# Optimization experiments

Measured on AMD Instinct MI355X. Metric: run time of the kernel, lower is better.

Reference implementation:

```python
"""Hybrid decoder trunk: DEPTH post-norm (DeepNorm) layers, each with a parallel-head-group token mixer
(differential attention | MoBA block-sparse attention | DSA indexer-sparse MLA attention) sharing one
combined input projection and one output projection, followed by a squared-ReLU MLP.

Inputs : x (BATCH, SEQ, D_MODEL) float32 plus learned parameters (per-layer ones stacked on a leading DEPTH axis).
Output : (BATCH, SEQ, D_MODEL) float32.
"""
import math
import jax, jax.numpy as jnp
from jax import lax
import numpy as np

D_MODEL = 4096
BATCH = 2
SEQ = 4096
DEPTH = 2

HEAD_DIM = 128
DIFF_HEADS = 6
DIFF_DV = 2 * HEAD_DIM
MOBA_HEADS = 10
DSA_HEADS = 10
MIX_WIDTH = DIFF_HEADS * DIFF_DV + MOBA_HEADS * HEAD_DIM + DSA_HEADS * HEAD_DIM
MOBA_BLOCK = 256
MOBA_TOPK = 3
MOBA_Q_CHUNK = 32
DSA_TOPK = 256
KV_LATENT = 512
IDX_HEADS = 32
IDX_DIM = 64
DSA_Q_CHUNK = 128
DENSE_Q_BLOCK = 128
NUM_BUCKETS = 32
MAX_DISTANCE = 128
N_BIAS_COLS = 2 * DIFF_HEADS + MOBA_HEADS + DSA_HEADS
D_FF = 4 * D_MODEL
ALPHA = (2.0 * DEPTH) ** 0.25
BETA = (8.0 * DEPTH) ** -0.25
LN_EPS = 1e-5
RMS_EPS = 1e-5
NEG_INF = -1e30
IN_SIZES = (2 * DIFF_HEADS * HEAD_DIM,
            2 * DIFF_HEADS * HEAD_DIM,
            DIFF_HEADS * DIFF_DV,
            MOBA_HEADS * HEAD_DIM,
            MOBA_HEADS * HEAD_DIM,
            MOBA_HEADS * HEAD_DIM,
            DSA_HEADS * HEAD_DIM,
            KV_LATENT,
            IDX_HEADS * IDX_DIM,
            IDX_DIM,
            IDX_HEADS)
D_IN = sum(IN_SIZES)


def _layer_norm(x, g, b):
    xf = x.astype(jnp.float32)
    mu = jnp.mean(xf, axis=-1, keepdims=True)
    var = jnp.mean(jnp.square(xf - mu), axis=-1, keepdims=True)
    y = (xf - mu) * lax.rsqrt(var + LN_EPS)
    return (y * g.astype(jnp.float32) + b.astype(jnp.float32)).astype(x.dtype)


def _standardize(x):
    xf = x.astype(jnp.float32)
    mu = jnp.mean(xf, axis=-1, keepdims=True)
    var = jnp.mean(jnp.square(xf - mu), axis=-1, keepdims=True)
    return ((xf - mu) * lax.rsqrt(var + LN_EPS)).astype(x.dtype)


def _rms_norm(x, g):
    xf = x.astype(jnp.float32)
    y = xf * lax.rsqrt(jnp.mean(jnp.square(xf), axis=-1, keepdims=True) + RMS_EPS)
    return (y * g.astype(jnp.float32)).astype(x.dtype)


def _t5_bucket(dist):
    """Causal T5 relative-position bucket of distance t - s (negative distances clipped to 0)."""
    n = jnp.maximum(dist, 0)
    max_exact = NUM_BUCKETS // 2
    nf = jnp.maximum(n, 1).astype(jnp.float32)
    large = max_exact + (jnp.log(nf / max_exact) / math.log(MAX_DISTANCE / max_exact)
                         * (NUM_BUCKETS - max_exact)).astype(jnp.int32)
    large = jnp.minimum(large, NUM_BUCKETS - 1)
    return jnp.where(n < max_exact, n, large)


def diff_attention(q, k, v, lam_vecs, subln_g, tab, lambda_init):
    """q,k: (B,T,H,2,d); v: (B,T,H,2d); tab: (NUM_BUCKETS, H*2). Returns (B,T,H*2d)."""
    B, T = q.shape[0], q.shape[1]
    qh = q.transpose(0, 2, 3, 1, 4)
    kh = k.transpose(0, 2, 3, 1, 4)
    vh = v.transpose(0, 2, 1, 3)
    lv = lam_vecs.astype(jnp.float32)
    lam = jnp.exp(jnp.sum(lv[0] * lv[1])) - jnp.exp(jnp.sum(lv[2] * lv[3])) + lambda_init
    key_pos = jnp.arange(T)
    scale = HEAD_DIM ** -0.5

    def block(i):
        q0 = i * DENSE_Q_BLOCK
        qb = lax.dynamic_slice_in_dim(qh, q0, DENSE_Q_BLOCK, axis=3)
        s = jnp.einsum('bhmqd,bhmkd->bhmqk', qb, kh).astype(jnp.float32) * scale
        dist = (q0 + jnp.arange(DENSE_Q_BLOCK))[:, None] - key_pos[None, :]
        bias = tab[_t5_bucket(dist)].reshape(DENSE_Q_BLOCK, T, DIFF_HEADS, 2).transpose(2, 3, 0, 1)
        s = jnp.where(dist >= 0, s + bias.astype(jnp.float32), NEG_INF)
        p = jax.nn.softmax(s, axis=-1)
        a = p[:, :, 0] - lam * p[:, :, 1]
        return jnp.einsum('bhqk,bhkd->bhqd', a.astype(vh.dtype), vh)

    o = lax.map(block, jnp.arange(T // DENSE_Q_BLOCK))
    o = o.transpose(1, 0, 3, 2, 4).reshape(B, T, DIFF_HEADS, DIFF_DV)
    o = _rms_norm(o, subln_g) * (1.0 - lambda_init)
    return o.reshape(B, T, DIFF_HEADS * DIFF_DV)


def moba_attention(q, k, v, tab):
    """q,k,v: (B,T,H,d); tab: (NUM_BUCKETS, H). Returns (B,T,H*d)."""
    B, T, H, d = q.shape
    nb = max(-(-T // MOBA_BLOCK), MOBA_TOPK)
    Lp = nb * MOBA_BLOCK
    pad = ((0, 0), (0, 0), (0, Lp - T), (0, 0))
    qh = q.transpose(0, 2, 1, 3)
    kh = jnp.pad(k.transpose(0, 2, 1, 3), pad)
    vh = jnp.pad(v.transpose(0, 2, 1, 3), pad)
    k_blocks = kh.reshape(B, H, nb, MOBA_BLOCK, d)
    v_blocks = vh.reshape(B, H, nb, MOBA_BLOCK, d)
    k_mean = jnp.mean(k_blocks.astype(jnp.float32), axis=3)
    bi = jnp.arange(B)[:, None, None, None]
    hi = jnp.arange(H)[None, :, None, None]
    hi5 = jnp.arange(H)[None, :, None, None, None]
    tab_t = tab.T
    scale = d ** -0.5

    def chunk(i):
        q0 = i * MOBA_Q_CHUNK
        t = q0 + jnp.arange(MOBA_Q_CHUNK)
        own = q0 // MOBA_BLOCK
        qc = lax.dynamic_slice_in_dim(qh, q0, MOBA_Q_CHUNK, axis=2)
        gate = jnp.einsum('bhqd,bhnd->bhqn', qc.astype(jnp.float32), k_mean)
        gate = jnp.where(jnp.arange(nb) < own, gate, NEG_INF)
        _, sel = lax.top_k(gate, MOBA_TOPK)
        valid = jnp.arange(MOBA_TOPK) < own
        ks = k_blocks[bi, hi, sel]
        vs = v_blocks[bi, hi, sel]
        s_sel = jnp.einsum('bhqd,bhqnkd->bhqnk', qc, ks).astype(jnp.float32) * scale
        pos_sel = sel[..., None] * MOBA_BLOCK + jnp.arange(MOBA_BLOCK)
        bias_sel = tab_t[hi5, _t5_bucket(t[None, None, :, None, None] - pos_sel)]
        s_sel = jnp.where(valid[:, None], s_sel + bias_sel.astype(jnp.float32), NEG_INF)
        k_own = lax.dynamic_slice_in_dim(kh, own * MOBA_BLOCK, MOBA_BLOCK, axis=2)
        v_own = lax.dynamic_slice_in_dim(vh, own * MOBA_BLOCK, MOBA_BLOCK, axis=2)
        s_own = jnp.einsum('bhqd,bhkd->bhqk', qc, k_own).astype(jnp.float32) * scale
        dist_own = t[:, None] - (own * MOBA_BLOCK + jnp.arange(MOBA_BLOCK))[None, :]
        bias_own = tab[_t5_bucket(dist_own)].transpose(2, 0, 1)
        s_own = jnp.where(dist_own >= 0, s_own + bias_own.astype(jnp.float32), NEG_INF)
        logits = jnp.concatenate([s_sel.reshape(B, H, MOBA_Q_CHUNK, MOBA_TOPK * MOBA_BLOCK), s_own], axis=-1)
        p = jax.nn.softmax(logits, axis=-1).astype(v.dtype)
        p_sel = p[..., :MOBA_TOPK * MOBA_BLOCK].reshape(B, H, MOBA_Q_CHUNK, MOBA_TOPK, MOBA_BLOCK)
        p_own = p[..., MOBA_TOPK * MOBA_BLOCK:]
        return (jnp.einsum('bhqnk,bhqnkd->bhqd', p_sel, vs)
                + jnp.einsum('bhqk,bhkd->bhqd', p_own, v_own))

    o = lax.map(chunk, jnp.arange(T // MOBA_Q_CHUNK))
    return o.transpose(1, 0, 3, 2, 4).reshape(B, T, H * d)


def dsa_attention(q, c_kv, q_idx, k_idx, w_idx, w_uk, w_uv, tab):
    """q: (B,T,H,d); c_kv: (B,T,C) latent; q_idx: (B,T,HI,dI); k_idx: (B,T,dI); w_idx: (B,T,HI);
    w_uk, w_uv: (H,C,d); tab: (NUM_BUCKETS, H). Returns (B,T,H*d)."""
    B, T, H, d = q.shape
    n_top = min(DSA_TOPK, T // 4)
    key_pos = jnp.arange(T)
    bi = jnp.arange(B)[:, None, None]
    scale = d ** -0.5

    def chunk(i):
        q0 = i * DSA_Q_CHUNK
        t = q0 + jnp.arange(DSA_Q_CHUNK)
        qi = lax.dynamic_slice_in_dim(q_idx, q0, DSA_Q_CHUNK, axis=1)
        wi = lax.dynamic_slice_in_dim(w_idx, q0, DSA_Q_CHUNK, axis=1)
        qc = lax.dynamic_slice_in_dim(q, q0, DSA_Q_CHUNK, axis=1)
        rel = jax.nn.relu(jnp.einsum('bqhe,bse->bqhs', qi, k_idx).astype(jnp.float32) * IDX_DIM ** -0.5)
        score = jnp.einsum('bqhs,bqh->bqs', rel, wi.astype(jnp.float32))
        score = jnp.where(key_pos[None, :] <= t[:, None], score, NEG_INF)
        _, sel = lax.top_k(score, n_top)
        valid = jnp.arange(n_top)[None, :] < (t + 1)[:, None]
        c_sel = c_kv[bi, sel]
        q_lat = jnp.einsum('bqhd,hcd->bqhc', qc, w_uk)
        s = jnp.einsum('bqhc,bqkc->bhqk', q_lat, c_sel).astype(jnp.float32) * scale
        bias = tab[_t5_bucket(t[None, :, None] - sel)].transpose(0, 3, 1, 2)
        s = jnp.where(valid, s + bias.astype(jnp.float32), NEG_INF)
        p = jax.nn.softmax(s, axis=-1).astype(c_kv.dtype)
        o_lat = jnp.einsum('bhqk,bqkc->bqhc', p, c_sel)
        return jnp.einsum('bqhc,hcd->bqhd', o_lat, w_uv)

    o = lax.map(chunk, jnp.arange(T // DSA_Q_CHUNK))
    return o.transpose(1, 0, 2, 3, 4).reshape(B, T, H * d)


def hybrid_layer(x, rel_bias, w_in, diff_lambda, diff_subln_g, kv_norm_g, w_uk, w_uv, w_o,
                 ln1_g, ln1_b, w_up, w_down, ln2_g, ln2_b, layer_idx):
    B, T, _ = x.shape
    proj = x @ w_in
    offs = np.cumsum(IN_SIZES)[:-1].tolist()
    dq, dk, dv, mq, mk, mv, cq, ckv, iq, ik, iw = jnp.split(proj, offs, axis=-1)
    lambda_init = 0.8 - 0.6 * math.exp(-0.3 * layer_idx)
    c0 = 2 * DIFF_HEADS
    c1 = c0 + MOBA_HEADS
    y_diff = diff_attention(dq.reshape(B, T, DIFF_HEADS, 2, HEAD_DIM),
                            dk.reshape(B, T, DIFF_HEADS, 2, HEAD_DIM),
                            dv.reshape(B, T, DIFF_HEADS, DIFF_DV),
                            diff_lambda, diff_subln_g, rel_bias[:, :c0], lambda_init)
    y_moba = moba_attention(mq.reshape(B, T, MOBA_HEADS, HEAD_DIM),
                            mk.reshape(B, T, MOBA_HEADS, HEAD_DIM),
                            mv.reshape(B, T, MOBA_HEADS, HEAD_DIM), rel_bias[:, c0:c1])
    y_dsa = dsa_attention(cq.reshape(B, T, DSA_HEADS, HEAD_DIM), _rms_norm(ckv, kv_norm_g),
                          iq.reshape(B, T, IDX_HEADS, IDX_DIM), _standardize(ik),
                          iw * IDX_HEADS ** -0.5, w_uk, w_uv, rel_bias[:, c1:])
    y = jnp.concatenate([y_diff, y_moba, y_dsa], axis=-1) @ w_o
    x = _layer_norm(ALPHA * x + y, ln1_g, ln1_b)
    h = jax.nn.relu(x @ w_up)
    x = _layer_norm(ALPHA * x + (h * h) @ w_down, ln2_g, ln2_b)
    return x


def setup_inputs(seed: int = 0) -> dict:
    key = jax.random.key(seed)
    ks = jax.random.split(key, 17)
    f32 = jnp.float32
    nrm = lambda k, shape: jax.random.normal(k, shape, f32)
    return {
        'x': nrm(ks[0], (BATCH, SEQ, D_MODEL)),
        'ln_emb_g': 1.0 + 0.02 * nrm(ks[1], (D_MODEL,)),
        'ln_emb_b': 0.02 * nrm(ks[2], (D_MODEL,)),
        'rel_bias': 0.2 * nrm(ks[3], (NUM_BUCKETS, N_BIAS_COLS)),
        'w_in': nrm(ks[4], (DEPTH, D_MODEL, D_IN)) * D_MODEL ** -0.5,
        'diff_lambda': 0.1 * nrm(ks[5], (DEPTH, 4, HEAD_DIM)),
        'diff_subln_g': 1.0 + 0.02 * nrm(ks[6], (DEPTH, DIFF_DV)),
        'kv_norm_g': 1.0 + 0.02 * nrm(ks[7], (DEPTH, KV_LATENT)),
        'w_uk': nrm(ks[8], (DEPTH, DSA_HEADS, KV_LATENT, HEAD_DIM)) * KV_LATENT ** -0.5,
        'w_uv': nrm(ks[9], (DEPTH, DSA_HEADS, KV_LATENT, HEAD_DIM)) * KV_LATENT ** -0.5,
        'w_o': nrm(ks[10], (DEPTH, MIX_WIDTH, D_MODEL)) * (MIX_WIDTH ** -0.5 * BETA),
        'ln1_g': 1.0 + 0.02 * nrm(ks[11], (DEPTH, D_MODEL)),
        'ln1_b': 0.02 * nrm(ks[12], (DEPTH, D_MODEL)),
        'w_up': nrm(ks[13], (DEPTH, D_MODEL, D_FF)) * D_MODEL ** -0.5,
        'w_down': nrm(ks[14], (DEPTH, D_FF, D_MODEL)) * (D_FF ** -0.5 * BETA),
        'ln2_g': 1.0 + 0.02 * nrm(ks[15], (DEPTH, D_MODEL)),
        'ln2_b': 0.02 * nrm(ks[16], (DEPTH, D_MODEL)),
    }


def reference(x, ln_emb_g, ln_emb_b, rel_bias, w_in, diff_lambda, diff_subln_g, kv_norm_g,
              w_uk, w_uv, w_o, ln1_g, ln1_b, w_up, w_down, ln2_g, ln2_b):
    h = _layer_norm(x, ln_emb_g, ln_emb_b)
    for l in range(DEPTH):
        h = hybrid_layer(h, rel_bias, w_in[l], diff_lambda[l], diff_subln_g[l], kv_norm_g[l],
                         w_uk[l], w_uv[l], w_o[l], ln1_g[l], ln1_b[l], w_up[l], w_down[l],
                         ln2_g[l], ln2_b[l], l)
    return h
```

## Files before the change

kernel.hip:

```cpp
#include <hip/hip_runtime.h>
#include <cstdio>
#include <cstdint>
#include <cmath>
namespace pg8 {
#define PG8_LAS __attribute__((address_space(3)))
typedef unsigned short bf16_t;
typedef short bf16x8 __attribute__((ext_vector_type(8)));
typedef float f32x4 __attribute__((ext_vector_type(4)));
typedef unsigned u32x4 __attribute__((ext_vector_type(4)));
constexpr int BM = 256, BK = 64, HALF = 128, HTB = HALF * BK * 2  , STAGE_BYTES = 8 * HTB, NXCD = 8, WGM = 8;

__host__ __device__ __forceinline__ int lds_byte(int r, int c) { const int st = (r >> 4) * 2 + (c >> 5), rr = r & 15, cc = c & 31, ob = rr * 64 + cc * 2; return st * 1024 + (ob ^ (((ob >> 9) & 1) << 5)); }
__host__ __device__ __forceinline__ void stage_rc(int b, int& R, int& C) { const int st = b / 1024, sb = b % 1024, swz = sb ^ (((sb >> 9) & 1) << 5); R = (st >> 1) * 16 + swz / 64; C = (st & 1) * 32 + (swz % 64) / 2; }
__host__ __device__ __forceinline__ int perm32(int rho) { const int n = rho >> 4, i = rho & 15; return 8 * (i >> 2) + 4 * n + (i & 3); }

struct Unit { int pm, pn; };
struct Gemm { const bf16_t* A; const bf16_t* Bt; int M, N, K; };

struct StaticOrder {
    int nM, nN, nwg, G, c;
    __host__ __device__ void init(int M, int N, int G_, int c_) { nM = M / BM; nN = N / BM; nwg = nM * nN; G = G_; c = c_; }
    __host__ __device__ bool next(int i, Unit& u) const {
        const long L = (long)i * G + c; if (L >= nwg) return false;
        int wgid = (int)L; { const int q = nwg / NXCD, r = nwg % NXCD, xcd = wgid % NXCD, off = wgid / NXCD; wgid = (xcd < r ? xcd * (q + 1) : r * (q + 1) + (xcd - r) * q) + off; }
        const int nig = WGM * nN, gid = wgid / nig, fm = gid * WGM, gsz = (nM - fm) < WGM ? (nM - fm) : WGM;
        u.pm = fm + ((wgid % nig) % gsz); u.pn = (wgid % nig) / gsz; return true;
    }
    __device__ __forceinline__ void a_ready(const Unit&) const {}
    __device__ __forceinline__ void done(const Unit&) const {}
};


__device__ __forceinline__ unsigned cvt_pk_bf16(float lo, float hi) { unsigned r; asm volatile("v_cvt_pk_bf16_f32 %0, %1, %2" : "=v"(r) : "v"(lo), "v"(hi)); return r; }
template <int ACT> struct EpiBf16 {
    static constexpr bool PERM = true, AFTER_DRAIN = false;
    bf16_t* O; int ldc;
    __device__ __forceinline__ void operator()(const f32x4 (&acc)[2][2][4][2], const Unit& u, int wr, int wc, int fr, int fq) const {
        const int row0 = u.pm * BM + wr * 64 + fr, col0 = u.pn * BM + wc * 32 + 8 * fq;
#pragma unroll
        for (int ai = 0; ai < 2; ++ai)
#pragma unroll
            for (int m = 0; m < 4; ++m) { bf16_t* rowp = O + (size_t)(row0 + ai * HALF + m * 16) * ldc + col0;
#pragma unroll
                for (int bj = 0; bj < 2; ++bj) { f32x4 v0 = acc[ai][bj][m][0], v1 = acc[ai][bj][m][1];
                    if (ACT == 1) {
#pragma unroll
                        for (int j = 0; j < 4; ++j) { const float a = fmaxf(v0[j], 0.f), b = fmaxf(v1[j], 0.f); v0[j] = a * a; v1[j] = b * b; } }
                    u32x4 w; w.x = cvt_pk_bf16(v0[0], v0[1]); w.y = cvt_pk_bf16(v0[2], v0[3]); w.z = cvt_pk_bf16(v1[0], v1[1]); w.w = cvt_pk_bf16(v1[2], v1[3]);
                    *(u32x4*)(rowp + bj * HALF) = w; } }
    }
};
struct EpiResBf16 {
    static constexpr bool PERM = true, AFTER_DRAIN = false;
    bf16_t* C; const bf16_t* R; int ldc; float alpha;
    __device__ __forceinline__ void operator()(const f32x4 (&acc)[2][2][4][2], const Unit& u, int wr, int wc, int fr, int fq) const {
        const int row0 = u.pm * BM + wr * 64 + fr, col0 = u.pn * BM + wc * 32 + 8 * fq;
#pragma unroll
        for (int ai = 0; ai < 2; ++ai)
#pragma unroll
            for (int m = 0; m < 4; ++m) { const size_t off = (size_t)(row0 + ai * HALF + m * 16) * ldc + col0;
#pragma unroll
                for (int bj = 0; bj < 2; ++bj) { const u32x4 rv = *(const u32x4*)(R + off + bj * HALF); const f32x4 v0 = acc[ai][bj][m][0], v1 = acc[ai][bj][m][1];
#define PG8_BL(w) __builtin_bit_cast(float, (w) << 16)
#define PG8_BH(w) __builtin_bit_cast(float, (w) & 0xffff0000u)
                    u32x4 w; w.x = cvt_pk_bf16(PG8_BL(rv.x) * alpha + v0[0], PG8_BH(rv.x) * alpha + v0[1]); w.y = cvt_pk_bf16(PG8_BL(rv.y) * alpha + v0[2], PG8_BH(rv.y) * alpha + v0[3]);
                    w.z = cvt_pk_bf16(PG8_BL(rv.z) * alpha + v1[0], PG8_BH(rv.z) * alpha + v1[1]); w.w = cvt_pk_bf16(PG8_BL(rv.w) * alpha + v1[2], PG8_BH(rv.w) * alpha + v1[3]);
#undef PG8_BL
#undef PG8_BH
                    *(u32x4*)(C + off + bj * HALF) = w; } }
    }
};

template <class Epi, class Sched, bool ALIGN_EPI = false, bool SP2 = false>
__device__ __forceinline__ void gemm_phase(PG8_LAS unsigned char* lds, const Gemm g, const Sched& S, const Epi& E) {
    int tid_ = threadIdx.x; asm volatile("" : "+v"(tid_));
    const int tid = tid_, wid = __builtin_amdgcn_readfirstlane(tid >> 6), lane = tid & 63, wr = wid >> 2, wc = wid & 3, fr = lane & 15, fq = lane >> 4;
    const int K = g.K, nt = K / BK;
    unsigned voffA[2], voffB[2];
#pragma unroll
    for (int i = 0; i < 2; ++i) { int R, C; stage_rc(tid * 16 + i * 8192, R, C); const int Rb = Epi::PERM ? ((R & ~31) + perm32(R & 31)) : R;
        voffA[i] = (unsigned)(R * K + C) * 2u; voffB[i] = (unsigned)(Rb * K + C) * 2u; }
    const size_t kstep = (size_t)(BK * 2);
    const size_t hstep = (size_t)HALF * K * 2;
    const size_t tstep = 2 * hstep;
    const unsigned ldsw = (unsigned)wid * 1024u;
    const int aoff = lds_byte(wr * 64 + fr, fq * 8), boff = lds_byte(wc * 32 + fr, fq * 8);
#define PG8_SA(b, h) (((b) * 2 + (h)) * HTB)
#define PG8_SB(b, h) ((4 + (b) * 2 + (h)) * HTB)
#define PG8_STAGE(bufoff, gbase, voff) do { _Pragma("unroll") for (int _i = 0; _i < 2; ++_i) \
        __builtin_amdgcn_global_load_lds((const unsigned*)((const char*)(gbase) + (voff)[_i]), (PG8_LAS unsigned*)(lds + (bufoff) + ldsw + _i * 8192), 16, 0, 0); } while (0)
#define PG8_LDA(dst, b, h) do { _Pragma("unroll") for (int m = 0; m < 4; ++m) _Pragma("unroll") for (int k = 0; k < 2; ++k) dst[m][k] = *(const PG8_LAS bf16x8*)(lds + PG8_SA(b, h) + aoff + m * 2048 + k * 1024); } while (0)
#define PG8_LDB(dst, b, h) do { _Pragma("unroll") for (int n = 0; n < 2; ++n) _Pragma("unroll") for (int k = 0; k < 2; ++k) dst[n][k] = *(const PG8_LAS bf16x8*)(lds + PG8_SB(b, h) + boff + n * 2048 + k * 1024); } while (0)
#define PG8_MMA(ai, bj, At, Bt) do { __builtin_amdgcn_s_setprio(1); _Pragma("unroll") for (int m = 0; m < 4; ++m) _Pragma("unroll") for (int n = 0; n < 2; ++n) _Pragma("unroll") for (int k = 0; k < 2; ++k) \
        acc[ai][bj][m][n] = __builtin_amdgcn_mfma_f32_16x16x32_bf16(Bt[n][k], At[m][k], acc[ai][bj][m][n], 0, 0, 0); __builtin_amdgcn_s_setprio(0); } while (0)
#define PG8_WAIT_V(n) asm volatile("s_waitcnt vmcnt(" #n ")" ::: "memory")
#define PG8_WAIT_L(n) asm volatile("s_waitcnt lgkmcnt(" #n ")" ::: "memory")
#define PG8_BAR __builtin_amdgcn_s_barrier()
#define PG8_SCHED __builtin_amdgcn_sched_barrier(0)
    Unit cur, nxt; int ui = 0;
    if (!S.next(0, cur)) return;
    f32x4 acc[2][2][4][2];
#pragma unroll
    for (int a = 0; a < 2; ++a)
#pragma unroll
        for (int b = 0; b < 2; ++b)
#pragma unroll
            for (int m = 0; m < 4; ++m)
#pragma unroll
                for (int n = 0; n < 2; ++n) acc[a][b][m][n] = (f32x4){0.f, 0.f, 0.f, 0.f};
    bf16x8 At[4][2], B0[2][2], B1[2][2];
    const char* cA = (const char*)g.A + (size_t)cur.pm * tstep; const char* cB = (const char*)g.Bt + (size_t)cur.pn * tstep;
    S.a_ready(cur);
    if constexpr (SP2) {
        PG8_STAGE(PG8_SB(0, 0), cB, voffB); PG8_STAGE(PG8_SB(0, 1), cB + hstep, voffB); PG8_STAGE(PG8_SA(0, 0), cA, voffA); PG8_STAGE(PG8_SA(0, 1), cA + hstep, voffA);
        if (wr == 1) PG8_BAR;
        PG8_WAIT_V(2); PG8_BAR;
        PG8_STAGE(PG8_SB(1, 0), cB + kstep, voffB); PG8_STAGE(PG8_SA(1, 0), cA + kstep, voffA); PG8_STAGE(PG8_SB(1, 1), cB + hstep + kstep, voffB);
        PG8_WAIT_V(6); PG8_BAR;
    } else {
        PG8_STAGE(PG8_SB(0, 0), cB, voffB); PG8_STAGE(PG8_SA(0, 0), cA, voffA); PG8_STAGE(PG8_SB(0, 1), cB + hstep, voffB); PG8_STAGE(PG8_SA(0, 1), cA + hstep, voffA);
        if (wr == 1) PG8_BAR;
        PG8_WAIT_V(4); PG8_BAR;
        PG8_STAGE(PG8_SB(1, 0), cB + kstep, voffB); PG8_STAGE(PG8_SA(1, 0), cA + kstep, voffA); PG8_STAGE(PG8_SB(1, 1), cB + hstep + kstep, voffB);
        PG8_WAIT_V(6); PG8_BAR;
    }
    for (;;) {
        const bool has_next = S.next(ui + 1, nxt);
        const char* nA = has_next ? (const char*)g.A + (size_t)nxt.pm * tstep : cA; const char* nB = has_next ? (const char*)g.Bt + (size_t)nxt.pn * tstep : cB;
        for (int t = 0; t < nt; t += 2) {
            const bool last = (t == nt - 2);
            const char* a1 = cA + (size_t)(t + 1) * kstep;
            const char* a2 = last ? nA : cA + (size_t)(t + 2) * kstep; const char* b2 = last ? nB : cB + (size_t)(t + 2) * kstep;
            const char* a3 = a2 + kstep; const char* b3 = b2 + kstep;
            if (last && has_next) S.a_ready(nxt);
            if constexpr (SP2) {
            PG8_LDB(B0, 0, 0); PG8_LDB(B1, 0, 1); PG8_SCHED; PG8_LDA(At, 0, 0); PG8_STAGE(PG8_SA(1, 1), a1 + hstep, voffA);
            PG8_WAIT_V(8); PG8_WAIT_L(0); PG8_BAR; PG8_MMA(0, 0, At, B0); PG8_MMA(0, 1, At, B1); PG8_BAR; PG8_SCHED;
            PG8_LDA(At, 0, 1); PG8_STAGE(PG8_SB(0, 0), b2, voffB); PG8_STAGE(PG8_SB(0, 1), b2 + hstep, voffB); PG8_STAGE(PG8_SA(0, 0), a2, voffA);
            PG8_WAIT_V(8); PG8_WAIT_L(0); PG8_BAR; PG8_MMA(1, 0, At, B0); PG8_MMA(1, 1, At, B1); PG8_BAR; PG8_SCHED;
            PG8_LDB(B0, 1, 0); PG8_LDB(B1, 1, 1); PG8_SCHED; PG8_LDA(At, 1, 0); PG8_STAGE(PG8_SA(0, 1), a2 + hstep, voffA);
            PG8_WAIT_V(8); PG8_WAIT_L(0); PG8_BAR; PG8_MMA(0, 0, At, B0); PG8_MMA(0, 1, At, B1); PG8_BAR; PG8_SCHED;
            PG8_LDA(At, 1, 1); PG8_STAGE(PG8_SB(1, 0), b3, voffB); PG8_STAGE(PG8_SB(1, 1), b3 + hstep, voffB); PG8_STAGE(PG8_SA(1, 0), a3, voffA);
            PG8_WAIT_V(8); PG8_WAIT_L(0); PG8_BAR; PG8_MMA(1, 0, At, B0); PG8_MMA(1, 1, At, B1); PG8_BAR; PG8_SCHED;
            } else {
            PG8_LDB(B0, 0, 0); PG8_SCHED; PG8_LDA(At, 0, 0); PG8_STAGE(PG8_SA(1, 1), a1 + hstep, voffA);
            PG8_WAIT_L(8); PG8_BAR; PG8_WAIT_L(0); PG8_MMA(0, 0, At, B0); PG8_BAR; PG8_SCHED;
            PG8_LDB(B1, 0, 1); PG8_STAGE(PG8_SB(0, 0), b2, voffB);
            PG8_BAR; PG8_WAIT_L(0); PG8_MMA(0, 1, At, B1); PG8_BAR;
            PG8_LDA(At, 0, 1); PG8_STAGE(PG8_SA(0, 0), a2, voffA);
            PG8_BAR; PG8_WAIT_L(0); PG8_MMA(1, 0, At, B0); PG8_BAR; PG8_SCHED;
            PG8_STAGE(PG8_SB(0, 1), b2 + hstep, voffB);
            PG8_WAIT_V(6); PG8_BAR; PG8_MMA(1, 1, At, B1); PG8_BAR;
            PG8_LDB(B0, 1, 0); PG8_SCHED; PG8_LDA(At, 1, 0); PG8_STAGE(PG8_SA(0, 1), a2 + hstep, voffA);
            PG8_WAIT_L(8); PG8_BAR; PG8_WAIT_L(0); PG8_MMA(0, 0, At, B0); PG8_BAR; PG8_SCHED;
            PG8_LDB(B1, 1, 1); PG8_STAGE(PG8_SB(1, 0), b3, voffB);
            PG8_BAR; PG8_WAIT_L(0); PG8_MMA(0, 1, At, B1); PG8_BAR;
            PG8_LDA(At, 1, 1); PG8_STAGE(PG8_SA(1, 0), a3, voffA);
            PG8_BAR; PG8_WAIT_L(0); PG8_MMA(1, 0, At, B0); PG8_BAR; PG8_SCHED;
            PG8_STAGE(PG8_SB(1, 1), b3 + hstep, voffB);
            PG8_WAIT_V(6); PG8_BAR; PG8_MMA(1, 1, At, B1); PG8_BAR;
            }
        }
        if constexpr (ALIGN_EPI) { if (wr == 0) PG8_BAR; }
        if constexpr (!Epi::AFTER_DRAIN) { E(acc, cur, wr, wc, fr, fq); S.done(cur); }
        if (!has_next) break;
#pragma unroll
        for (int a = 0; a < 2; ++a)
#pragma unroll
            for (int b = 0; b < 2; ++b)
#pragma unroll
                for (int m = 0; m < 4; ++m)
#pragma unroll
                    for (int n = 0; n < 2; ++n) acc[a][b][m][n] = (f32x4){0.f, 0.f, 0.f, 0.f};
        cur = nxt; cA = nA; cB = nB; ++ui;
        if constexpr (ALIGN_EPI) { if (wr == 1) PG8_BAR; }
    }
    PG8_WAIT_V(0);
    if constexpr (!ALIGN_EPI) { if (wr == 0) PG8_BAR; }
    PG8_BAR;
    if constexpr (Epi::AFTER_DRAIN) { E.fused(acc, cur, wr, wc, fr, fq, lds, wid, lane); S.done(cur); }
#undef PG8_SA
#undef PG8_SB
#undef PG8_STAGE
#undef PG8_LDA
#undef PG8_LDB
#undef PG8_MMA
#undef PG8_WAIT_V
#undef PG8_WAIT_L
#undef PG8_BAR
#undef PG8_SCHED
}
}


#ifndef PG8_SP2
#define PG8_SP2 true
#endif
#ifndef PG8_ALIGN
#define PG8_ALIGN true
#endif
constexpr int NB = 2, T = 4096, DM = 4096, M = NB * T, DEPTH = 2, HD = 128;
constexpr int DIFF_H = 6, MOBA_H = 10, DSA_H = 10, KVL = 512, IDX_H = 32, IDX_D = 64, DFF = 16384, DIN = 12384, DINM = 12288, NTAIL = 96;
constexpr int O_DQ = 0, O_DK = 1536, O_DV = 3072, O_MQ = 4608, O_MK = 5888, O_MV = 7168, O_CQ = 8448, O_CKV = 9728, O_IQ = 10240, O_IK = 12288, O_IW = 12352;
constexpr float ALPHA = 1.4142135623730951f;
constexpr float LN_EPS = 1e-5f, RMS_EPS = 1e-5f, NEG_INF = -1e30f;
constexpr float SCALE = 0.08838834764831845f;
constexpr int NWAVES = 8;

constexpr size_t MiB = 1u << 20;
constexpr size_t WS_CTL = 0, CTL_ZERO_BYTES = 1 * MiB;
constexpr size_t SZ_WIN = 97 * MiB, SZ_WO = 32 * MiB, SZ_WUP = 128 * MiB, SZ_WDN = 128 * MiB, SZ_WL = SZ_WIN + SZ_WO + SZ_WUP + SZ_WDN;
constexpr size_t WS_W = 1 * MiB;
constexpr size_t WS_WUK = WS_W + 2 * SZ_WL;
constexpr size_t WS_WUVT = WS_WUK + 3 * MiB;
constexpr size_t WS_H = WS_WUVT + 3 * MiB;
constexpr size_t WS_XN = WS_H + 128 * MiB;
constexpr size_t WS_PROJ = WS_XN + 64 * MiB;
constexpr size_t WS_TAIL = WS_PROJ + 192 * MiB;
constexpr size_t WS_Y = WS_TAIL + 3 * MiB;
constexpr size_t WS_Z = WS_Y + 64 * MiB;
constexpr size_t WS_HID = WS_Z + 128 * MiB;
constexpr size_t WS_QLAT = WS_HID + 256 * MiB;
constexpr size_t WS_OLAT = WS_QLAT + 80 * MiB;
constexpr size_t WS_DIFFO = WS_OLAT + 80 * MiB;
constexpr size_t WS_CKVN = WS_DIFFO + 48 * MiB;
constexpr size_t WS_KI = WS_CKVN + 8 * MiB;
constexpr size_t WS_WI = WS_KI + 1 * MiB;
constexpr size_t WS_KMEAN = WS_WI + 1 * MiB;
constexpr size_t WS_MMASK = WS_KMEAN + 1 * MiB;
constexpr size_t WS_SEL = WS_MMASK + 1 * MiB;
constexpr size_t WS_END = WS_SEL + 4 * MiB;
static_assert(WS_END <= (size_t)2047 * MiB, "d_ws map must fit 4x the largest tensor (2048 MiB)");
constexpr int CW_TMO = 0, CW_CODE = 1;
constexpr int CW_BAR = 4096;
constexpr int MAX_LAUNCHES = 40;

constexpr int RING_OFF = 0, RING_BYTES = 159744;
constexpr int LDSCTL_OFF = RING_BYTES, MISC_OFF = LDSCTL_OFF + 320;
constexpr int LDS_BYTES = 163840;
static_assert(MISC_OFF + 128 <= LDS_BYTES, "LDS map");

#define GAS __attribute__((address_space(1)))
#define LAS __attribute__((address_space(3)))
typedef unsigned short bf16;
typedef unsigned v4u __attribute__((ext_vector_type(4)));
typedef unsigned v2u __attribute__((ext_vector_type(2)));
typedef float f32x4 __attribute__((ext_vector_type(4)));
typedef float f32x16 __attribute__((ext_vector_type(16)));
typedef short bf16x8 __attribute__((ext_vector_type(8)));
typedef short s16x4 __attribute__((ext_vector_type(4)));
typedef GAS unsigned gu32;
typedef GAS unsigned long long gu64;
#define RLX_AGENT __ATOMIC_RELAXED, __HIP_MEMORY_SCOPE_AGENT
#define LDS_WAIT() asm volatile("s_waitcnt lgkmcnt(0)" ::: "memory")
#define VM_WAIT() asm volatile("s_waitcnt vmcnt(0)" ::: "memory")
__device__ __forceinline__ unsigned f2bf(float f) { unsigned u = __builtin_bit_cast(unsigned, f); return (u + 0x7fffu + ((u >> 16) & 1u)) >> 16; }
__device__ __forceinline__ unsigned pk2(float lo, float hi) { return f2bf(lo) | (f2bf(hi) << 16); }
__device__ __forceinline__ float bf2f(unsigned short b) { return __builtin_bit_cast(float, (unsigned)b << 16); }
__device__ __forceinline__ float bflo(unsigned w) { return __builtin_bit_cast(float, w << 16); }
__device__ __forceinline__ float bfhi(unsigned w) { return __builtin_bit_cast(float, w & 0xffff0000u); }

__constant__ unsigned char c_bucket[128] = {0, 1, 2, 3, 4, 5, 6, 7, 8, 9, 10, 11, 12, 13, 14, 15, 16, 16, 16, 17, 17, 18, 18, 18, 19, 19, 19, 20, 20, 20, 20, 21, 21, 21, 21, 22, 22, 22, 22, 22, 23, 23, 23, 23, 23, 23, 24, 24, 24, 24, 24, 24, 25, 25, 25, 25, 25, 25, 25, 26, 26, 26, 26, 26, 26, 26, 26, 27, 27, 27, 27, 27, 27, 27, 27, 27, 27, 28, 28, 28, 28, 28, 28, 28, 28, 28, 28, 29, 29, 29, 29, 29, 29, 29, 29, 29, 29, 29, 29, 30, 30, 30, 30, 30, 30, 30, 30, 30, 30, 30, 30, 30, 30, 31, 31, 31, 31, 31, 31, 31, 31, 31, 31, 31, 31, 31, 31, 31};
__device__ __forceinline__ int bucket(int dist) { return dist < 0 ? 0 : (dist > 127 ? 31 : (int)c_bucket[dist]); }


#define XB_TMO      128
#define XB_XCNT(j)  (256  + 64 * (j))
#define XB_XSUB(j)  (1280 + 64 * (j))
#define XB_XGEN(j)  (2304 + 64 * (j))
#define XB_TOP      3328
#define XB_TOPGEN   3392
#define XCD_BAR_WORDS 3456
#define XB_SPIN_CAP (1u << 18)

__device__ __forceinline__ unsigned xb_ld(unsigned* p)              { return __hip_atomic_load(p, __ATOMIC_RELAXED, __HIP_MEMORY_SCOPE_AGENT); }
__device__ __forceinline__ unsigned xb_add(unsigned* p, unsigned v) { return __hip_atomic_fetch_add(p, v, __ATOMIC_RELAXED, __HIP_MEMORY_SCOPE_AGENT); }
__device__ __forceinline__ unsigned xb_xcc_id() { return (unsigned)__builtin_amdgcn_s_getreg((3 << 11) | 20) & 0xFu; }
#define XB_SPIN(cond, bar) do { unsigned _sp = 0; while (cond) { __builtin_amdgcn_s_sleep(1); \
    if ((++_sp & 255u) == 0u) { if (xb_ld(&(bar)[XB_TMO])) break; if (_sp > XB_SPIN_CAP) { atomicAdd(&(bar)[XB_TMO], 1u); break; } } } } while (0)

struct XcdBarrier {
    unsigned* bar; unsigned x;
    volatile LAS unsigned* st;
};

__device__ __forceinline__ XcdBarrier xcd_barrier_post(unsigned* bar, volatile LAS unsigned* st) {
    XcdBarrier b; b.bar = bar; b.x = xb_xcc_id(); b.st = st;
    if (threadIdx.x == 0) (void)xb_add(&bar[XB_XCNT(b.x)], 1u);
    return b;
}
__device__ __forceinline__ void xcd_barrier_complete(unsigned* bar, unsigned x, unsigned& nloc, unsigned& nx) {
    const unsigned G = gridDim.x * gridDim.y * gridDim.z;
    unsigned sum, cnt, mine, sp = 0u;
    for (;;) {
        sum = 0u; cnt = 0u; mine = 0u;
#pragma unroll
        for (unsigned j = 0; j < 16; ++j) { const unsigned c = xb_ld(&bar[XB_XCNT(j)]); sum += c; cnt += (c > 0u) ? 1u : 0u; mine = (j == x) ? c : mine; }
        if (sum == G) break;
        __builtin_amdgcn_s_sleep(1);
        if ((++sp & 255u) == 0u) { if (xb_ld(&bar[XB_TMO])) break; if (sp > XB_SPIN_CAP) { atomicAdd(&bar[XB_TMO], 1u); break; } }
    }
    nloc = mine > 0u ? mine : 1u; nx = cnt > 0u ? cnt : 1u;
}

__device__ __forceinline__ void xcd_barrier(const XcdBarrier& b) {
    asm volatile("s_waitcnt vmcnt(0)" ::: "memory");
    __syncthreads();
    if (threadIdx.x == 0) {
        unsigned* bar = b.bar;
        __builtin_amdgcn_s_waitcnt(0);
        unsigned nloc = b.st[0], nx = b.st[1];
        if (nloc == 0u) { xcd_barrier_complete(bar, b.x, nloc, nx); b.st[0] = nloc; b.st[1] = nx; }
        const unsigned old = xb_add(&bar[XB_XSUB(b.x)], 1u);
        const unsigned gen = old / nloc;
        if (old + 1u == (gen + 1u) * nloc) {
            __builtin_amdgcn_fence(__ATOMIC_RELEASE, "agent");
            asm volatile("s_waitcnt vmcnt(0)" ::: "memory");
            const unsigned og = xb_add(&bar[XB_TOP], 1u);
            const unsigned tg = og / nx;
            if (og + 1u == (tg + 1u) * nx) xb_add(&bar[XB_TOPGEN], 1u);
            else XB_SPIN(xb_ld(&bar[XB_TOPGEN]) == tg, bar);
            __builtin_amdgcn_fence(__ATOMIC_ACQUIRE, "agent");
            xb_add(&bar[XB_XGEN(b.x)], 1u);
            asm volatile("s_waitcnt vmcnt(0)" ::: "memory");
        } else {
            XB_SPIN(xb_ld(&bar[XB_XGEN(b.x)]) == gen, bar);
            __builtin_amdgcn_fence(__ATOMIC_ACQUIRE, "agent");
            asm volatile("s_waitcnt vmcnt(0)" ::: "memory");
        }
    }
    __syncthreads();
}


struct Frame {
    LAS unsigned char* lds;
    volatile LAS unsigned* MISC;
    gu32* ctl;
    int tid, lane, wave;
    int vcu, G;
    unsigned char* ws;
    const float* in[17];
    float* out;
};
__device__ __forceinline__ float wave_sum(float v) {
#pragma unroll
    for (int o = 1; o < 64; o <<= 1) v += __shfl_xor(v, o);
    return v;
}
__device__ __forceinline__ void p0_transpose_item(const float* W, int K, int N, bf16* WT, int row_off, LAS float* scr, int item, int lane) {
    const int nblk = N / 32, kb = item / nblk, nb = item % nblk, k0 = 64 * kb, n0 = 32 * nb;
    float wv[32];
#pragma unroll
    for (int i = 0; i < 32; ++i) wv[i] = __builtin_nontemporal_load(W + (size_t)(k0 + 2 * i + (lane >> 5)) * N + n0 + (lane & 31));
#pragma unroll
    for (int i = 0; i < 32; ++i) scr[(2 * i + (lane >> 5)) * 33 + (lane & 31)] = wv[i];
    LDS_WAIT(); asm volatile("" ::: "memory");
    const int c = lane & 7;
#pragma unroll
    for (int j = 0; j < 4; ++j) { const int n = (lane >> 3) + 8 * j; const LAS float* s = scr + (8 * c) * 33 + n;
        v4u o; o.x = pk2(s[0 * 33], s[1 * 33]); o.y = pk2(s[2 * 33], s[3 * 33]); o.z = pk2(s[4 * 33], s[5 * 33]); o.w = pk2(s[6 * 33], s[7 * 33]);
        __builtin_nontemporal_store(o, (GAS v4u*)(WT + (size_t)(row_off + n0 + n) * K + k0 + 8 * c)); }
    LDS_WAIT(); asm volatile("" ::: "memory");
}
template <bool IN_BF16>
__device__ __forceinline__ void ln_row(int lane, const void* zrow, const float* g, const float* b, float* hrow, bf16* xrow) {
    f32x4 v[16]; float s = 0.f;
    if (IN_BF16) { const GAS v2u* zr = (const GAS v2u*)zrow + lane;
#pragma unroll
        for (int j = 0; j < 16; ++j) { const v2u w = zr[64 * j]; v[j] = (f32x4){bflo(w.x), bfhi(w.x), bflo(w.y), bfhi(w.y)}; s += (v[j].x + v[j].y) + (v[j].z + v[j].w); } }
    else { const GAS f32x4* zr = (const GAS f32x4*)zrow + lane;
#pragma unroll
        for (int j = 0; j < 16; ++j) { v[j] = zr[64 * j]; s += (v[j].x + v[j].y) + (v[j].z + v[j].w); } }
    const float mean = wave_sum(s) * (1.f / DM); float s2 = 0.f;
#pragma unroll
    for (int j = 0; j < 16; ++j) { v[j] = v[j] - mean; s2 += (v[j].x * v[j].x + v[j].y * v[j].y) + (v[j].z * v[j].z + v[j].w * v[j].w); }
    const float rstd = 1.f / sqrtf(wave_sum(s2) * (1.f / DM) + LN_EPS);
    const GAS f32x4* gr = (const GAS f32x4*)g + lane; const GAS f32x4* br = (const GAS f32x4*)b + lane;
#pragma unroll
    for (int j = 0; j < 16; ++j) { const f32x4 o = v[j] * rstd * gr[64 * j] + br[64 * j];
        if (hrow) ((GAS f32x4*)hrow + lane)[64 * j] = o;
        if (xrow) ((GAS unsigned long long*)xrow + lane)[64 * j] = (unsigned long long)pk2(o.x, o.y) | ((unsigned long long)pk2(o.z, o.w) << 32); }
}
__device__ __forceinline__ bf16* w_layer(Frame& F, int l, int which) {
    const size_t o = WS_W + (size_t)l * SZ_WL + (which == 0 ? 0 : which == 1 ? SZ_WIN : which == 2 ? SZ_WIN + SZ_WO : SZ_WIN + SZ_WO + SZ_WUP);
    return (bf16*)(F.ws + o);
}
__device__ __forceinline__ void p0_prologue(Frame& F) {
    int lane = F.lane; asm volatile("" : "+v"(lane));
    LAS float* scr = (LAS float*)(F.lds + RING_OFF + F.wave * 16384);
    const int gw = F.vcu * NWAVES + F.wave, NGW = F.G * NWAVES;
    constexpr int I_IN = (DM / 64) * (DIN / 32), I_O = (DM / 64) * (DM / 32), I_UP = (DM / 64) * (DFF / 32), I_DN = (DFF / 64) * (DM / 32), I_UV = (KVL / 64) * (HD / 32) * DSA_H;
    constexpr int PER_L = I_IN + I_O + I_UP + I_DN + I_UV, NITEMS = DEPTH * PER_L;
    for (int it = gw; it < NITEMS; it += NGW) {
        const int l = it / PER_L; int r = it - l * PER_L;
        if (r < I_IN) { p0_transpose_item(F.in[4] + (size_t)l * DM * DIN, DM, DIN, w_layer(F, l, 0), 0, scr, r, lane); continue; } r -= I_IN;
        if (r < I_O) { p0_transpose_item(F.in[10] + (size_t)l * DM * DM, DM, DM, w_layer(F, l, 1), 0, scr, r, lane); continue; } r -= I_O;
        if (r < I_UP) { p0_transpose_item(F.in[13] + (size_t)l * DM * DFF, DM, DFF, w_layer(F, l, 2), 0, scr, r, lane); continue; } r -= I_UP;
        if (r < I_DN) { p0_transpose_item(F.in[14] + (size_t)l * DFF * DM, DFF, DM, w_layer(F, l, 3), 0, scr, r, lane); continue; } r -= I_DN;
        { const int h = r / ((KVL / 64) * (HD / 32)), rr = r % ((KVL / 64) * (HD / 32));
          p0_transpose_item(F.in[9] + ((size_t)l * DSA_H + h) * KVL * HD, KVL, HD, (bf16*)(F.ws + WS_WUVT) + ((size_t)l * DSA_H + h) * HD * KVL, 0, scr, rr, lane); }
    }
    { const GAS f32x4* src = (const GAS f32x4*)F.in[8]; GAS v2u* dst = (GAS v2u*)(F.ws + WS_WUK); const int n4 = DEPTH * DSA_H * KVL * HD / 4;
      for (int i = gw * 64 + lane; i < n4; i += NGW * 64) { const f32x4 v = src[i]; v2u o; o.x = pk2(v.x, v.y); o.y = pk2(v.z, v.w); dst[i] = o; } }
    for (int m = gw; m < M; m += NGW) ln_row<false>(lane, F.in[0] + (size_t)m * DM, F.in[1], F.in[2], nullptr, (bf16*)(F.ws + WS_XN) + (size_t)m * DM);
}
__device__ __forceinline__ void tail_phase(Frame& F, const bf16* XN, const bf16* WT, float* TAIL) {
    LAS float* part = (LAS float*)(F.lds + RING_OFF);
    int lane = F.lane; asm volatile("" : "+v"(lane));
    const int w = F.wave, fr = lane & 15, fq = lane >> 4;
    for (int unit = F.vcu; unit < M / 32; unit += F.G) {
        const int m0 = unit * 32;
        f32x4 acc[2][6];
#pragma unroll
        for (int i = 0; i < 2; ++i)
#pragma unroll
            for (int j = 0; j < 6; ++j) acc[i][j] = (f32x4){0.f, 0.f, 0.f, 0.f};
        const bf16* ap = XN + (size_t)(m0 + fr) * DM + w * 512 + 8 * fq; const bf16* bp = WT + (size_t)fr * DM + w * 512 + 8 * fq;
#pragma unroll 4
        for (int ks = 0; ks < 16; ++ks) {
            bf16x8 a[2], b[6];
#pragma unroll
            for (int i = 0; i < 2; ++i) a[i] = *(const GAS bf16x8*)(ap + (size_t)i * 16 * DM + ks * 32);
#pragma unroll
            for (int j = 0; j < 6; ++j) b[j] = *(const GAS bf16x8*)(bp + (size_t)j * 16 * DM + ks * 32);
#pragma unroll
            for (int i = 0; i < 2; ++i)
#pragma unroll
                for (int j = 0; j < 6; ++j) acc[i][j] = __builtin_amdgcn_mfma_f32_16x16x32_bf16(a[i], b[j], acc[i][j], 0, 0, 0);
        }
#pragma unroll
        for (int i = 0; i < 2; ++i)
#pragma unroll
            for (int j = 0; j < 6; ++j)
#pragma unroll
                for (int r = 0; r < 4; ++r) part[(w * 32 + i * 16 + fq * 4 + r) * 96 + j * 16 + fr] = acc[i][j][r];
        __syncthreads();
        for (int o = F.tid; o < 32 * 96; o += NWAVES * 64) { float s = 0.f;
#pragma unroll
            for (int ww = 0; ww < 8; ++ww) s += part[ww * 32 * 96 + o];
            TAIL[(size_t)m0 * 96 + o] = s; }
        __syncthreads();
    }
}
__device__ __forceinline__ void ln_phase(Frame& F, const bf16* Z, const float* g, const float* b, float* Fout, bf16* Xout) {
    int lane = F.lane; asm volatile("" : "+v"(lane));
    const int gw = F.vcu * NWAVES + F.wave, NGW = F.G * NWAVES;
    for (int m = gw; m < M; m += NGW) ln_row<true>(lane, Z + (size_t)m * DM, g, b, Fout ? Fout + (size_t)m * DM : nullptr, Xout ? Xout + (size_t)m * DM : nullptr);
}


namespace fa {
constexpr int NW = 8, QBLK = 32, KVBLK = 64, QB = NW * QBLK, D = 128;
constexpr int SHM_V = KVBLK * D * 2, SHM_K = KVBLK * D * 2;
constexpr int NSLOT = 3, SLOT = SHM_K + SHM_V;
constexpr int OFF_RING = 0, OFF_WS = OFF_RING + NSLOT * SLOT, OFF_BT = OFF_WS + NW * 64 * 4, BT_PAD = 96, BT_N = BT_PAD + 256, LDS_BYTES = OFF_BT + BT_N * 4;
constexpr float THR = 8.f;
#define KSWZ(row, colB) ((row) * 256 + ((colB) ^ (((row) & 7) << 4)))
#define SBAR() __builtin_amdgcn_sched_barrier(0)
__device__ __forceinline__ int v_st(int k, int c) { const int kk = (k & ~0xC) | ((k & 4) << 1) | ((k & 8) >> 1); return ((kk >> 3) * 4 + (c >> 5)) * 512 + ((kk & 7) * 32 + (c & 31)) * 2; }
__device__ __forceinline__ int v_rd_base(int lane) { return ((lane & 3) << 3) | (((lane >> 2) & 3) << 6) | (((lane >> 4) & 1) << 5) | (((lane >> 5) & 1) << 8); }
constexpr int v_rd_off(int d0, int ks, int half) { return d0 * 512 + ks * 4096 + half * 2048; }
__device__ __forceinline__ int crow(int r, int hi) { return (r & 3) + 8 * (r >> 2) + 4 * hi; }
__device__ __forceinline__ unsigned cvtpk(float lo, float hi) { unsigned r; asm volatile("v_cvt_pk_bf16_f32 %0, %1, %2" : "=v"(r) : "v"(lo), "v"(hi)); return r; }

__device__ __forceinline__ void bias_mask_tile(f32x16& p0, f32x16& p1, int dq, const LAS float* bt) {
    const float NEG = -__builtin_inff();
    const LAS float* b = bt + BT_PAD + dq - 59;
    float b0[16], b1[16];
#pragma unroll
    for (int r = 0; r < 16; ++r) { const int c = (r & 3) + 8 * (r >> 2); b0[r] = b[59 - c]; b1[r] = b[59 - c - 32]; }
#pragma unroll
    for (int r = 0; r < 16; ++r) {
        const int c = (r & 3) + 8 * (r >> 2);
        p0[r] = (dq - c) >= 0 ? p0[r] + b0[r] : NEG;
        p1[r] = (dq - c - 32) >= 0 ? p1[r] + b1[r] : NEG;
    }
}
__device__ __forceinline__ void partialSM(f32x16& p0, f32x16& p1, float& m_reg, float& alpha, float bc) {
    float pmax = p0[0];
#pragma unroll
    for (int r = 1; r < 16; ++r) pmax = fmaxf(pmax, p0[r]);
#pragma unroll
    for (int r = 0; r < 16; ++r) pmax = fmaxf(pmax, p1[r]);
    { auto rr = __builtin_amdgcn_permlane32_swap(__float_as_uint(pmax), __float_as_uint(pmax), false, false);
      pmax = fmaxf(__uint_as_float(rr[0]), __uint_as_float(rr[1])); }
    pmax += bc;
    constexpr float C2 = 1.4426950408889634f * SCALE;
    float mn;
    if (__builtin_expect(__all((pmax - m_reg) * SCALE <= THR), 1)) { mn = m_reg; alpha = 1.f; }
    else { mn = fmaxf(m_reg, pmax); alpha = __builtin_amdgcn_exp2f((m_reg - mn) * C2); m_reg = mn; }
    const float mnL = (bc - mn) * C2;
#pragma unroll
    for (int r = 0; r < 16; ++r) p0[r] = __builtin_amdgcn_exp2f(fmaf(p0[r], C2, mnL));
#pragma unroll
    for (int r = 0; r < 16; ++r) p1[r] = __builtin_amdgcn_exp2f(fmaf(p1[r], C2, mnL));
}
__device__ __forceinline__ void finishSM(f32x16& p0, f32x16& p1, float alpha, float& l_reg, bf16x8& pa0, bf16x8& pa1, bf16x8& pa2, bf16x8& pa3) {
    float ps = 0;
#pragma unroll
    for (int r = 0; r < 16; ++r) ps += p0[r];
#pragma unroll
    for (int r = 0; r < 16; ++r) ps += p1[r];
    { auto rr = __builtin_amdgcn_permlane32_swap(__float_as_uint(ps), __float_as_uint(ps), false, false);
      ps = __uint_as_float(rr[0]) + __uint_as_float(rr[1]); }
    l_reg = l_reg * alpha + ps;
#define PK4(P, B_, OUT) do { unsigned a0 = cvtpk(P[B_+0], P[B_+1]), a1 = cvtpk(P[B_+2], P[B_+3]);                          \
        unsigned b0 = cvtpk(P[B_+4], P[B_+5]), b1 = cvtpk(P[B_+6], P[B_+7]);                                             \
        auto r0 = __builtin_amdgcn_permlane32_swap(a0, b0, false, false); auto r1 = __builtin_amdgcn_permlane32_swap(a1, b1, false, false); \
        v4u w = {r0[0], r1[0], r0[1], r1[1]}; OUT = __builtin_bit_cast(bf16x8, w); } while (0)
    PK4(p0, 0, pa0); PK4(p0, 8, pa1); PK4(p1, 0, pa2); PK4(p1, 8, pa3);
#undef PK4
}
#define FA_RD128(dst, addr, off) asm volatile("ds_read_b128 %0, %1 offset:%2" : "=v"(dst) : "v"(addr), "i"(off) : "memory")
__device__ __forceinline__ void qkt(f32x16& p0, f32x16& p1, const LAS char* Kb, int r32, int hi, const bf16x8* qr) {
    p0 = f32x16{}; p1 = f32x16{};
    unsigned kb[4];
#pragma unroll
    for (int dd = 0; dd < 4; ++dd) kb[dd] = (unsigned)(size_t)(Kb + KSWZ(r32, (dd * 16 + hi * 8) * 2));
    bf16x8 a0[4], a1[4], c0[4], c1[4];
#pragma unroll
    for (int dd = 0; dd < 4; ++dd) { FA_RD128(a0[dd], kb[dd], 0); FA_RD128(a1[dd], kb[dd], 32 * 256); }
#pragma unroll
    for (int dd = 0; dd < 4; ++dd) { FA_RD128(c0[dd], kb[dd], 128); FA_RD128(c1[dd], kb[dd], 128 + 32 * 256); }
    asm volatile("s_waitcnt lgkmcnt(8)" ::: "memory"); SBAR();
#pragma unroll
    for (int dd = 0; dd < 4; ++dd) { p0 = __builtin_amdgcn_mfma_f32_32x32x16_bf16(a0[dd], qr[dd], p0, 0, 0, 0); p1 = __builtin_amdgcn_mfma_f32_32x32x16_bf16(a1[dd], qr[dd], p1, 0, 0, 0); }
    asm volatile("s_waitcnt lgkmcnt(0)" ::: "memory"); SBAR();
#pragma unroll
    for (int dd = 0; dd < 4; ++dd) { p0 = __builtin_amdgcn_mfma_f32_32x32x16_bf16(c0[dd], qr[4 + dd], p0, 0, 0, 0); p1 = __builtin_amdgcn_mfma_f32_32x32x16_bf16(c1[dd], qr[4 + dd], p1, 0, 0, 0); }
}
__device__ __forceinline__ void pv_tile(f32x16* o, int vb0, bf16x8 pa0, bf16x8 pa1, bf16x8 pa2, bf16x8 pa3) {
#define TRRD(dst, off) asm volatile("ds_read_b64_tr_b16 %0, %1 offset:%2" : "=&v"(dst) : "v"(vb0), "i"(off) : "memory")
#define PV_D0(d0) do { s16x4 l0, l1, l2, l3, h0, h1, h2, h3; constexpr int b_ = v_rd_off(d0, 0, 0);   \
        TRRD(l0, b_); TRRD(h0, b_ + 2048); TRRD(l1, b_ + 4096); TRRD(h1, b_ + 6144); TRRD(l2, b_ + 8192); TRRD(h2, b_ + 10240); TRRD(l3, b_ + 12288); TRRD(h3, b_ + 14336); \
        asm volatile("s_waitcnt lgkmcnt(0)" ::: "memory"); SBAR();   \
        o[d0] = __builtin_amdgcn_mfma_f32_32x32x16_bf16(pa0, (bf16x8){l0[0], l0[1], l0[2], l0[3], h0[0], h0[1], h0[2], h0[3]}, o[d0], 0, 0, 0);   \
        o[d0] = __builtin_amdgcn_mfma_f32_32x32x16_bf16(pa1, (bf16x8){l1[0], l1[1], l1[2], l1[3], h1[0], h1[1], h1[2], h1[3]}, o[d0], 0, 0, 0);   \
        o[d0] = __builtin_amdgcn_mfma_f32_32x32x16_bf16(pa2, (bf16x8){l2[0], l2[1], l2[2], l2[3], h2[0], h2[1], h2[2], h2[3]}, o[d0], 0, 0, 0);   \
        o[d0] = __builtin_amdgcn_mfma_f32_32x32x16_bf16(pa3, (bf16x8){l3[0], l3[1], l3[2], l3[3], h3[0], h3[1], h3[2], h3[3]}, o[d0], 0, 0, 0); } while (0)
    PV_D0(0); PV_D0(1); PV_D0(2); PV_D0(3);
#undef PV_D0
#undef TRRD
}

template <bool MOBA>
__device__ __forceinline__ void unit(LAS unsigned char* lds, const bf16* Q, const bf16* K, const bf16* V, bf16* O, int ldq, int ldk, int ldv, int ldo, int P0,
                                     const float* biascol, const unsigned* mmask, int mstride) {
    int tid_ = threadIdx.x; asm volatile("" : "+v"(tid_));
    const int tid = tid_, wid = __builtin_amdgcn_readfirstlane(tid >> 6), lane = tid & 63, r32 = lane & 31, hi = lane >> 5;
    LAS float* wsf = (LAS float*)(lds + OFF_WS) + wid * 64; LAS float* li_l = wsf; LAS float* al_l = wsf + 32;
    LAS float* bt = (LAS float*)(lds + OFF_BT);
    const float bfar = biascol[31 * 32] * (1.f / SCALE);
    const int NT = (P0 + QB) / KVBLK;
    const int qlo = P0 + wid * QBLK, qm = qlo + r32 - 4 * hi;
    const int own = P0 >> 8;
    unsigned mw = 0u; if (MOBA) mw = mmask[(size_t)(qlo + r32) * mstride];
    float m_reg = -1e30f, l_reg = 0.f; f32x16 o[4] = {};
    const int vrb = v_rd_base(lane);
    bf16x8 qr[8];
#pragma unroll
    for (int d0 = 0; d0 < 8; ++d0) qr[d0] = *(const GAS bf16x8*)(Q + (size_t)(qlo + r32) * ldq + d0 * 16 + hi * 8);
    int ksrc[2], vsrc[2];
#pragma unroll
    for (int jj = 0; jj < 2; ++jj) { const int j = 2 * wid + jj, row = 4 * j + (lane >> 4); ksrc[jj] = row * ldk + (((lane & 15) ^ (row & 7)) << 3);
        const int s = 2 * j + (lane >> 5), kk = (s >> 2) * 8 + ((lane & 31) >> 2), c = (s & 3) * 32 + (lane & 3) * 8, key = (kk & ~0xC) | ((kk & 4) << 1) | ((kk & 8) >> 1);
        vsrc[jj] = key * ldv + c; }
#define FA_ISSUE(t_) do { const int sl_ = (t_) % NSLOT; const bf16* kt_ = K + (size_t)((t_) * KVBLK) * ldk; const bf16* vt_ = V + (size_t)((t_) * KVBLK) * ldv; \
        _Pragma("unroll") for (int jj = 0; jj < 2; ++jj) { \
            __builtin_amdgcn_global_load_lds((const GAS unsigned*)(kt_ + ksrc[jj]), (LAS unsigned*)(lds + OFF_RING + sl_ * SLOT + (2 * wid + jj) * 1024), 16, 0, 0); \
            __builtin_amdgcn_global_load_lds((const GAS unsigned*)(vt_ + vsrc[jj]), (LAS unsigned*)(lds + OFF_RING + sl_ * SLOT + SHM_K + (2 * wid + jj) * 1024), 16, 0, 0); } } while (0)
    __syncthreads();
    for (int i = tid; i < BT_N; i += NW * 64) { const int d = i - BT_PAD; bt[i] = biascol[bucket(d < 0 ? 0 : d) * 32] * (1.f / SCALE); }
    asm volatile("s_waitcnt vmcnt(0) lgkmcnt(0)" ::: "memory");
    FA_ISSUE(0); if (NT > 1) FA_ISSUE(1);
    for (int t = 0; t < NT; ++t) {
        const int kb = t * KVBLK; const LAS unsigned char* slot = lds + OFF_RING + (t % NSLOT) * SLOT;
        if (t + 1 < NT) asm volatile("s_waitcnt vmcnt(4)" ::: "memory"); else asm volatile("s_waitcnt vmcnt(0)" ::: "memory");
        __builtin_amdgcn_s_barrier();
        asm volatile("" ::: "memory"); SBAR();
        if (t + 2 < NT) FA_ISSUE(t + 2);
        if (kb <= qlo + QBLK - 1) {
        f32x16 p0, p1; float alpha; bf16x8 pa0, pa1, pa2, pa3;
        qkt(p0, p1, (const LAS char*)slot, r32, hi, qr);
        const bool near = kb + KVBLK - 1 > qlo - 113;
        float bc = near ? 0.f : bfar;
        if (MOBA) { const int n = kb >> 8; if (n < own && !((mw >> n) & 1u)) bc = -__builtin_inff(); }
        if (near) bias_mask_tile(p0, p1, qm - kb, bt);
        partialSM(p0, p1, m_reg, alpha, bc);
        finishSM(p0, p1, alpha, l_reg, pa0, pa1, pa2, pa3);
        if (__any(alpha < 1.f)) { if (hi == 0) al_l[r32] = alpha; asm volatile("s_waitcnt lgkmcnt(0)" ::: "memory");
#pragma unroll
            for (int d_ = 0; d_ < 4; ++d_)
#pragma unroll
                for (int r = 0; r < 16; ++r) o[d_][r] *= al_l[crow(r, hi)]; }
        SBAR();
        pv_tile(o, (int)(unsigned)(size_t)(slot + SHM_K) + vrb, pa0, pa1, pa2, pa3);
        }
    }
#undef FA_ISSUE
    if (hi == 0) li_l[r32] = l_reg; asm volatile("s_waitcnt lgkmcnt(0)" ::: "memory");
    bf16* Ow = O + (size_t)qlo * ldo;
#pragma unroll
    for (int r = 0; r < 16; ++r) { const int orow = crow(r, hi); const float rl = __builtin_amdgcn_rcpf(li_l[orow]);
#pragma unroll
        for (int d0 = 0; d0 < 4; ++d0) { const float v = o[d0][r] * rl; const float vn = __shfl_xor(v, 1);
            if ((r32 & 1) == 0) *(GAS unsigned*)(Ow + (size_t)orow * ldo + d0 * 32 + r32) = cvtpk(v, vn); } }
}
#undef KSWZ
#undef SBAR
}


__device__ __forceinline__ float lambda_init_of(int l) { return l == 0 ? 0.2f : 0.35550906759096925f; }

__device__ __forceinline__ void prep_phase(Frame& F, int l) {
    int lane = F.lane; asm volatile("" : "+v"(lane));
    const int gw = F.vcu * NWAVES + F.wave, NGW = F.G * NWAVES;
    const bf16* PROJ = (const bf16*)(F.ws + WS_PROJ); const float* TAIL = (const float*)(F.ws + WS_TAIL);
    bf16* CKVN = (bf16*)(F.ws + WS_CKVN); bf16* KI = (bf16*)(F.ws + WS_KI); float* WI = (float*)(F.ws + WS_WI); float* KMEAN = (float*)(F.ws + WS_KMEAN);
    const float* kvg = F.in[7] + (size_t)l * KVL;
    const f32x4 g0 = *(const GAS f32x4*)(kvg + lane * 8), g1 = *(const GAS f32x4*)(kvg + lane * 8 + 4);
    for (int m = gw; m < M; m += NGW) {
        const v4u cw = *(const GAS v4u*)(PROJ + (size_t)m * DINM + O_CKV + lane * 8);
        float c[8] = {bflo(cw.x), bfhi(cw.x), bflo(cw.y), bfhi(cw.y), bflo(cw.z), bfhi(cw.z), bflo(cw.w), bfhi(cw.w)};
        float ss = 0.f;
#pragma unroll
        for (int j = 0; j < 8; ++j) ss += c[j] * c[j];
        const float r = 1.f / sqrtf(wave_sum(ss) * (1.f / KVL) + RMS_EPS);
        v4u o; o.x = pk2(c[0] * r * g0.x, c[1] * r * g0.y); o.y = pk2(c[2] * r * g0.z, c[3] * r * g0.w); o.z = pk2(c[4] * r * g1.x, c[5] * r * g1.y); o.w = pk2(c[6] * r * g1.z, c[7] * r * g1.w);
        *(GAS v4u*)(CKVN + (size_t)m * KVL + lane * 8) = o;
        const float kv = TAIL[(size_t)m * NTAIL + lane];
        const float mean = wave_sum(kv) * (1.f / 64.f); const float d = kv - mean;
        const float var = wave_sum(d * d) * (1.f / 64.f);
        KI[(size_t)m * 64 + lane] = (bf16)f2bf(d / sqrtf(var + LN_EPS));
        if (lane < 32) WI[(size_t)m * 32 + lane] = TAIL[(size_t)m * NTAIL + 64 + lane] * (0.17677669529663687f * 0.125f);
    }
    { LAS float* red = (LAS float*)(F.lds + RING_OFF);
      for (int it = F.vcu; it < NB * MOBA_H * 16; it += F.G) {
        const int n = it & 15, bh = it >> 4, b = bh / MOBA_H, h = bh % MOBA_H;
        const bf16* kp = PROJ + (size_t)(b * T + n * 256 + F.wave * 32) * DINM + O_MK + h * HD + 2 * lane; unsigned wq[32];
#pragma unroll
        for (int j = 0; j < 32; ++j) wq[j] = *(const GAS unsigned*)(kp + (size_t)j * DINM);
        float s0 = 0.f, s1 = 0.f;
#pragma unroll
        for (int j = 0; j < 32; ++j) { s0 += bflo(wq[j]); s1 += bfhi(wq[j]); }
        __syncthreads();
        red[F.wave * 128 + 2 * lane] = s0; red[F.wave * 128 + 2 * lane + 1] = s1;
        __syncthreads();
        if (F.wave == 0) { float a0 = 0.f, a1 = 0.f;
#pragma unroll
            for (int ww = 0; ww < 8; ++ww) { a0 += red[ww * 128 + 2 * lane]; a1 += red[ww * 128 + 2 * lane + 1]; }
            KMEAN[(size_t)it * HD + 2 * lane] = a0 * (1.f / 256.f); KMEAN[(size_t)it * HD + 2 * lane + 1] = a1 * (1.f / 256.f); }
      } }
}
__device__ __forceinline__ float quad_sum(float v) {
    v += __builtin_bit_cast(float, __builtin_amdgcn_mov_dpp(__builtin_bit_cast(int, v), 0xB1, 0xF, 0xF, true));
    v += __builtin_bit_cast(float, __builtin_amdgcn_mov_dpp(__builtin_bit_cast(int, v), 0x4E, 0xF, 0xF, true));
    return v;
}
__device__ __forceinline__ void moba_select_phase(Frame& F) {
    int lane = F.lane; asm volatile("" : "+v"(lane));
    const int gw = F.vcu * NWAVES + F.wave, NGW = F.G * NWAVES, n = lane >> 2, part = lane & 3;
    const bf16* PROJ = (const bf16*)(F.ws + WS_PROJ); const float* KMEAN = (const float*)(F.ws + WS_KMEAN); unsigned* MMASK = (unsigned*)(F.ws + WS_MMASK);
    for (int m4 = gw; m4 < M / 4; m4 += NGW) {
        const int m0 = m4 * 4, b = m0 / T, own = (m0 % T) >> 8;
        for (int h = 0; h < MOBA_H; ++h) {
            f32x4 km[8];
            const float* kp = KMEAN + ((size_t)((b * MOBA_H + h) * 16 + n)) * HD + part * 32;
#pragma unroll
            for (int i = 0; i < 8; ++i) km[i] = n < own ? *(const GAS f32x4*)(kp + 4 * i) : (f32x4){0.f, 0.f, 0.f, 0.f};
#pragma unroll
            for (int tk = 0; tk < 4; ++tk) {
                const bf16* qp = PROJ + (size_t)(m0 + tk) * DINM + O_MQ + h * HD + part * 32; float g = 0.f;
#pragma unroll
                for (int i = 0; i < 4; ++i) { const v4u qw = *(const GAS v4u*)(qp + 8 * i);
                    g += bflo(qw.x) * km[2 * i].x + bfhi(qw.x) * km[2 * i].y + bflo(qw.y) * km[2 * i].z + bfhi(qw.y) * km[2 * i].w
                       + bflo(qw.z) * km[2 * i + 1].x + bfhi(qw.z) * km[2 * i + 1].y + bflo(qw.w) * km[2 * i + 1].z + bfhi(qw.w) * km[2 * i + 1].w; }
                g = quad_sum(g);
                float v1 = 0.f, v2 = 0.f, v3 = 0.f; int i1 = -1, i2 = -1, i3 = -1;
#pragma unroll
                for (int nn = 0; nn < 15; ++nn) { const float gg = __builtin_bit_cast(float, __builtin_amdgcn_readlane(__builtin_bit_cast(int, g), 4 * nn));
                    if (nn < own) {
                        if (i1 < 0 || gg > v1) { v3 = v2; i3 = i2; v2 = v1; i2 = i1; v1 = gg; i1 = nn; }
                        else if (i2 < 0 || gg > v2) { v3 = v2; i3 = i2; v2 = gg; i2 = nn; }
                        else if (i3 < 0 || gg > v3) { v3 = gg; i3 = nn; } } }
                unsigned mask = 0u; if (i1 >= 0) mask |= 1u << i1; if (i2 >= 0) mask |= 1u << i2; if (i3 >= 0) mask |= 1u << i3;
                if (lane == 0) MMASK[(size_t)(m0 + tk) * MOBA_H + h] = mask;
            }
        }
    }
}
__device__ __forceinline__ void attn_phase(Frame& F) {
    const bf16* PROJ = (const bf16*)(F.ws + WS_PROJ); bf16* DIFFO = (bf16*)(F.ws + WS_DIFFO); bf16* Y = (bf16*)(F.ws + WS_Y);
    const unsigned* MMASK = (const unsigned*)(F.ws + WS_MMASK); const float* tab = F.in[3];
    constexpr int PER_QB = NB * (DIFF_H * 4 + MOBA_H), NU = 16 * PER_QB;
    for (int r = 0;; ++r) {
        const int i = r * F.G + ((r & 1) ? F.G - 1 - F.vcu : F.vcu); if (i >= NU) break;
        const int qb = 15 - i / PER_QB, j = i % PER_QB, P0 = qb * 256;
        if (j < NB * DIFF_H * 4) {
            const int b = j / (DIFF_H * 4), vh = j % (DIFF_H * 4), h = vh >> 2, mp = (vh >> 1) & 1, half = vh & 1;
            const bf16* base = PROJ + (size_t)(b * T) * DINM;
            fa::unit<false>(F.lds + RING_OFF, base + O_DQ + h * 256 + mp * 128, base + O_DK + h * 256 + mp * 128, base + O_DV + h * 256 + half * 128,
                            DIFFO + (size_t)(b * T) * (DIFF_H * 512) + (h * 2 + mp) * 256 + half * 128, DINM, DINM, DINM, DIFF_H * 512, P0, tab + h * 2 + mp, nullptr, 0);
        } else {
            const int jj = j - NB * DIFF_H * 4, b = jj / MOBA_H, h = jj % MOBA_H;
            const bf16* base = PROJ + (size_t)(b * T) * DINM;
            fa::unit<true>(F.lds + RING_OFF, base + O_MQ + h * HD, base + O_MK + h * HD, base + O_MV + h * HD, Y + (size_t)(b * T) * DM + 1536 + h * HD, DINM, DINM, DINM, DM, P0,
                           tab + 12 + h, MMASK + (size_t)(b * T) * MOBA_H + h, MOBA_H);
        }
    }
}
__device__ __forceinline__ void post_phase(Frame& F, int l) {
    int lane = F.lane; asm volatile("" : "+v"(lane));
    const int gw = F.vcu * NWAVES + F.wave, NGW = F.G * NWAVES;
    const bf16* DIFFO = (const bf16*)(F.ws + WS_DIFFO); bf16* Y = (bf16*)(F.ws + WS_Y);
    const float* lv = F.in[5] + (size_t)l * 512; const float* sg = F.in[6] + (size_t)l * 256;
    const float e1 = wave_sum(lv[lane] * lv[128 + lane] + lv[64 + lane] * lv[192 + lane]), e2 = wave_sum(lv[256 + lane] * lv[384 + lane] + lv[320 + lane] * lv[448 + lane]);
    const float li = lambda_init_of(l), lam = expf(e1) - expf(e2) + li;
    const f32x4 g = *(const GAS f32x4*)(sg + lane * 4);
    for (int it0 = gw * 4; it0 < M * DIFF_H; it0 += NGW * 4) {
        v2u a[4], c[4];
#pragma unroll
        for (int u = 0; u < 4; ++u) { const int it = it0 + u, m = it / DIFF_H, h = it % DIFF_H; const bf16* p = DIFFO + (size_t)m * (DIFF_H * 512) + h * 512 + lane * 4;
            a[u] = *(const GAS v2u*)p; c[u] = *(const GAS v2u*)(p + 256); }
#pragma unroll
        for (int u = 0; u < 4; ++u) { const int it = it0 + u, m = it / DIFF_H, h = it % DIFF_H;
            const float o0 = bflo(a[u].x) - lam * bflo(c[u].x), o1 = bfhi(a[u].x) - lam * bfhi(c[u].x), o2 = bflo(a[u].y) - lam * bflo(c[u].y), o3 = bfhi(a[u].y) - lam * bfhi(c[u].y);
            const float r = 1.f / sqrtf(wave_sum(o0 * o0 + o1 * o1 + o2 * o2 + o3 * o3) * (1.f / 256.f) + RMS_EPS) * (1.f - li);
            v2u o; o.x = pk2(o0 * r * g.x, o1 * r * g.y); o.y = pk2(o2 * r * g.z, o3 * r * g.w);
            *(GAS v2u*)(Y + (size_t)m * DM + h * 256 + lane * 4) = o; }
    }
}


template <int KK>
__device__ __forceinline__ void sg_unit(const bf16* A, int lda, const bf16* B, bf16* C, int ldc, int lane) {
    const int fr = lane & 15, fq = lane >> 4;
    f32x4 acc[2][8];
#pragma unroll
    for (int i = 0; i < 2; ++i)
#pragma unroll
        for (int j = 0; j < 8; ++j) acc[i][j] = (f32x4){0.f, 0.f, 0.f, 0.f};
    const bf16* ap = A + (size_t)fr * lda + 8 * fq; const bf16* bp = B + (size_t)fr * KK + 8 * fq;
#pragma unroll 4
    for (int ks = 0; ks < KK / 32; ++ks) {
        bf16x8 a[2], b[8];
#pragma unroll
        for (int i = 0; i < 2; ++i) a[i] = *(const GAS bf16x8*)(ap + (size_t)i * 16 * lda + ks * 32);
#pragma unroll
        for (int j = 0; j < 8; ++j) b[j] = *(const GAS bf16x8*)(bp + (size_t)j * 16 * KK + ks * 32);
#pragma unroll
        for (int i = 0; i < 2; ++i)
#pragma unroll
            for (int j = 0; j < 8; ++j) acc[i][j] = __builtin_amdgcn_mfma_f32_16x16x32_bf16(b[j], a[i], acc[i][j], 0, 0, 0);
    }
#pragma unroll
    for (int i = 0; i < 2; ++i)
#pragma unroll
        for (int j = 0; j < 8; ++j) { v2u o; o.x = pk2(acc[i][j][0], acc[i][j][1]); o.y = pk2(acc[i][j][2], acc[i][j][3]);
            *(GAS v2u*)(C + (size_t)(i * 16 + fr) * ldc + j * 16 + 4 * fq) = o; }
}
__device__ __forceinline__ void qlat_phase(Frame& F, int l) {
    int lane = F.lane; asm volatile("" : "+v"(lane));
    const int gw = F.vcu * NWAVES + F.wave, NGW = F.G * NWAVES;
    const bf16* PROJ = (const bf16*)(F.ws + WS_PROJ); const bf16* WUK = (const bf16*)(F.ws + WS_WUK) + (size_t)l * DSA_H * KVL * HD; bf16* QLAT = (bf16*)(F.ws + WS_QLAT);
    for (int wu = gw; wu < (M / 32) * DSA_H * 4; wu += NGW) { const int tt = wu / (DSA_H * 4), rem = wu % (DSA_H * 4), h = rem >> 2, cg = rem & 3;
        sg_unit<HD>(PROJ + (size_t)(tt * 32) * DINM + O_CQ + h * HD, DINM, WUK + ((size_t)h * KVL + cg * 128) * HD, QLAT + (size_t)(tt * 32) * (DSA_H * KVL) + h * KVL + cg * 128, DSA_H * KVL, lane); }
}
__device__ __forceinline__ void dsa_out_phase(Frame& F, int l) {
    int lane = F.lane; asm volatile("" : "+v"(lane));
    const int gw = F.vcu * NWAVES + F.wave, NGW = F.G * NWAVES;
    const bf16* OLAT = (const bf16*)(F.ws + WS_OLAT); const bf16* WUVT = (const bf16*)(F.ws + WS_WUVT) + (size_t)l * DSA_H * HD * KVL; bf16* Y = (bf16*)(F.ws + WS_Y);
    for (int wu = gw; wu < (M / 32) * DSA_H; wu += NGW) { const int tt = wu / DSA_H, h = wu % DSA_H;
        sg_unit<KVL>(OLAT + (size_t)(tt * 32) * (DSA_H * KVL) + h * KVL, DSA_H * KVL, WUVT + (size_t)h * HD * KVL, Y + (size_t)(tt * 32) * DM + 2816 + h * HD, DM, lane); }
}

typedef short v4i16_t __attribute__((ext_vector_type(4)));
namespace dsa {
constexpr int G = 4;
constexpr int KT = 256, KSTR = 144;
constexpr int NB1 = 1024;
constexpr int SZ_KI = KT * KSTR, OFF_KI = 0, OFF_SC = 2 * SZ_KI, OFF_HIST = OFF_SC + G * 16384, OFF_SEL = OFF_HIST + G * NB1 * 4, OFF_CNT = OFF_SEL + G * 512  , CNT_W = 64  , LDS_END = OFF_CNT + G * CNT_W * 4;
static_assert(LDS_END <= RING_BYTES, "dsa select LDS map");
__device__ __forceinline__ unsigned fkey(float f) { const unsigned u = __float_as_uint(f); return (u & 0x80000000u) ? ~u : (u | 0x80000000u); }
__device__ __forceinline__ int crow(int r, int hi) { return (r & 3) + 8 * (r >> 2) + 4 * hi; }
}
__device__ __forceinline__ void dsa_select_phase(Frame& F) {
    using namespace dsa;
    int tid_ = threadIdx.x; asm volatile("" : "+v"(tid_));
    const int tid = tid_, lane = tid & 63, w = __builtin_amdgcn_readfirstlane(tid >> 6), g = w >> 1, par = w & 1, r32 = lane & 31, hi = lane >> 5;
    LAS unsigned char* L = F.lds + RING_OFF;
    LAS float* sc = (LAS float*)(L + OFF_SC) + g * 4096; LAS unsigned* hist = (LAS unsigned*)(L + OFF_HIST) + g * NB1;
    LAS unsigned* bmp = (LAS unsigned*)(L + OFF_SEL) + g * 128; LAS unsigned* cnt = (LAS unsigned*)(L + OFF_CNT) + g * CNT_W;
    LAS unsigned* cnt_all = (LAS unsigned*)(L + OFF_CNT);
    const bf16* PROJ = (const bf16*)(F.ws + WS_PROJ); const bf16* KI = (const bf16*)(F.ws + WS_KI); const float* WI = (const float*)(F.ws + WS_WI); unsigned short* SEL = (unsigned short*)(F.ws + WS_SEL);
    constexpr int NGRP = M / G;
    for (int rr = 0;; ++rr) {
        const int i = rr * F.G + ((rr & 1) ? F.G - 1 - F.vcu : F.vcu); if (i >= NGRP) break;
        const int b = i & 1, t0 = T - G - G * (i >> 1), t = t0 + g; const size_t row = (size_t)b * T + t;
        if (t0 + G - 1 < 256) {
            if (par == 0) { const unsigned e = lane * 4; v2u o; o.x = e | ((e + 1) << 16); o.y = (e + 2) | ((e + 3) << 16); *(GAS v2u*)(SEL + row * 256 + lane * 4) = o; }
            continue; }
        bf16x8 aq[4]; float wv[16];
#pragma unroll
        for (int ks = 0; ks < 4; ++ks) aq[ks] = *(const GAS bf16x8*)(PROJ + row * DINM + O_IQ + r32 * IDX_D + 16 * ks + 8 * hi);
#pragma unroll
        for (int r = 0; r < 16; ++r) wv[r] = WI[row * IDX_H + crow(r, hi)];
        const int ntile = (t0 + G - 1) / KT + 1;
        const bf16* kib = KI + (size_t)b * T * IDX_D;
        v4u sa0, sa1, sa2, sa3, sb0, sb1, sb2, sb3;
        const int p0k = tid >> 3, p0c = tid & 7;
#define DS_LOAD(R, tl) do { const bf16* s_ = kib + (size_t)((tl) * KT + p0k) * IDX_D + p0c * 8; R##0 = *(const GAS v4u*)s_; R##1 = *(const GAS v4u*)(s_ + 64 * IDX_D); R##2 = *(const GAS v4u*)(s_ + 128 * IDX_D); R##3 = *(const GAS v4u*)(s_ + 192 * IDX_D); } while (0)
#define DS_WRITE(R, bf) do { LAS unsigned char* d_ = L + OFF_KI + (bf) * SZ_KI + p0k * KSTR + p0c * 16; *(LAS v4u*)d_ = R##0; *(LAS v4u*)(d_ + 64 * KSTR) = R##1; *(LAS v4u*)(d_ + 128 * KSTR) = R##2; *(LAS v4u*)(d_ + 192 * KSTR) = R##3; } while (0)
        __syncthreads();
        if (tid < G * CNT_W) cnt_all[tid] = 0u;
        ((LAS unsigned*)(L + OFF_SEL))[tid] = 0u;
        DS_LOAD(sa, 0); if (ntile > 1) DS_LOAD(sb, 1);
        DS_WRITE(sa, 0);
        __syncthreads();
        float smin = 3.0e38f, smax = -3.0e38f;
#define DS_STEP(tl, RL, RW) do { const int bufi = (tl) & 1; \
            if ((tl) + 2 < ntile) DS_LOAD(RL, (tl) + 2); \
            { const unsigned kbase = (unsigned)(size_t)(L + OFF_KI + bufi * SZ_KI + (par * 32 + r32) * KSTR + 16 * hi); \
              bf16x8 kf[4][4]; \
              _Pragma("unroll") for (int sb_ = 0; sb_ < 4; ++sb_) \
                  _Pragma("unroll") for (int ks = 0; ks < 4; ++ks) asm volatile("ds_read_b128 %0, %1 offset:%2" : "=v"(kf[sb_][ks]) : "v"(kbase), "i"(sb_ * 64 * KSTR + ks * 32) : "memory"); \
              _Pragma("unroll") for (int sb_ = 0; sb_ < 4; ++sb_) { const int sub = par + 2 * sb_, key = (tl) * KT + sub * 32 + r32; \
                if (sb_ == 0) asm volatile("s_waitcnt lgkmcnt(12)" ::: "memory"); else if (sb_ == 1) asm volatile("s_waitcnt lgkmcnt(8)" ::: "memory"); \
                else if (sb_ == 2) asm volatile("s_waitcnt lgkmcnt(4)" ::: "memory"); else asm volatile("s_waitcnt lgkmcnt(0)" ::: "memory"); \
                __builtin_amdgcn_sched_barrier(0); \
                f32x16 acc = {}; \
                _Pragma("unroll") for (int ks = 0; ks < 4; ++ks) acc = __builtin_amdgcn_mfma_f32_32x32x16_bf16(aq[ks], kf[sb_][ks], acc, 0, 0, 0); \
                float s = 0.f; \
                _Pragma("unroll") for (int r = 0; r < 16; ++r) s += wv[r] * fmaxf(acc[r], 0.f); \
                { auto rr = __builtin_amdgcn_permlane32_swap(__float_as_uint(s), __float_as_uint(s), false, false); s = __uint_as_float(rr[0]) + __uint_as_float(rr[1]); } \
                if (hi == 0 && key <= t) { sc[key] = s; smin = fminf(smin, s); smax = fmaxf(smax, s); } } } \
            if ((tl) + 1 < ntile) DS_WRITE(RW, bufi ^ 1); \
            __syncthreads(); } while (0)
        for (int tl = 0; tl < ntile; tl += 2) { DS_STEP(tl, sa, sb); if (tl + 1 < ntile) DS_STEP(tl + 1, sb, sa); }
#undef DS_STEP
#undef DS_LOAD
#undef DS_WRITE
#pragma unroll
        for (int o = 1; o < 64; o <<= 1) { smin = fminf(smin, __shfl_xor(smin, o)); smax = fmaxf(smax, __shfl_xor(smax, o)); }
        if (lane == 0) { cnt[4 + 2 * par] = __float_as_uint(smin); cnt[5 + 2 * par] = __float_as_uint(smax); }
        for (int e = tid; e < G * NB1; e += NWAVES * 64) ((LAS unsigned*)(L + OFF_HIST))[e] = 0u;
        __syncthreads();
        const float lo = fminf(__uint_as_float(cnt[4]), __uint_as_float(cnt[6])), hi_ = fmaxf(__uint_as_float(cnt[5]), __uint_as_float(cnt[7]));
        const float bscale = hi_ > lo ? ((float)NB1 - 0.5f) / (hi_ - lo) : 0.f;
        const int n = t + 1;
        for (int e = par * 64 + lane; e < n; e += 128) { int bin = (int)((sc[e] - lo) * bscale); bin = bin > NB1 - 1 ? NB1 - 1 : bin;
            __hip_atomic_fetch_add(&hist[bin], 1u, __ATOMIC_RELAXED, __HIP_MEMORY_SCOPE_WORKGROUP); }
        __syncthreads();
        int B1, need; unsigned hB1;
        { unsigned hh[16]; unsigned tot = 0;
#pragma unroll
          for (int q = 0; q < 4; ++q) { const v4u v = *(const LAS v4u*)&hist[16 * lane + 4 * q]; hh[4 * q] = v.x; hh[4 * q + 1] = v.y; hh[4 * q + 2] = v.z; hh[4 * q + 3] = v.w; tot += v.x + v.y + v.z + v.w; }
          unsigned suf = tot;
#pragma unroll
          for (int o = 1; o < 64; o <<= 1) { const unsigned v = __shfl_down(suf, o); if (lane + o < 64) suf += v; }
          const unsigned long long bal = __ballot(suf >= 256u);
          const int ls = 63 - __builtin_clzll(bal | 1ull);
          unsigned cum = suf - tot; int bb = 0; unsigned cg = 0, hb = 0; bool found = false;
#pragma unroll
          for (int q = 15; q >= 0; --q) { if (!found) { if (cum + hh[q] >= 256u) { bb = q; cg = cum; hb = hh[q]; found = true; } else cum += hh[q]; } }
          B1 = 16 * ls + __shfl(bb, ls); need = 256 - (int)__shfl(cg, ls); hB1 = __shfl(hb, ls); }
        if (lane == 0 && par == 0) { cnt[2] = 0xFFFFFFFFu; cnt[3] = 0u; }
        __syncthreads();
        LAS unsigned short* cand = (LAS unsigned short*)(cnt + 8);
        { unsigned kmn = 0xFFFFFFFFu, kmx = 0u;
          for (int e = par * 64 + lane; e < n; e += 128) { const float s = sc[e]; int bin = (int)((s - lo) * bscale); bin = bin > NB1 - 1 ? NB1 - 1 : bin;
              if (bin > B1) __hip_atomic_fetch_or(&bmp[e >> 5], 1u << (e & 31), __ATOMIC_RELAXED, __HIP_MEMORY_SCOPE_WORKGROUP);
              else if (bin == B1) { const unsigned pos = __hip_atomic_fetch_add(&cnt[0], 1u, __ATOMIC_RELAXED, __HIP_MEMORY_SCOPE_WORKGROUP); if (pos < 64u) cand[pos] = (unsigned short)e;
                  const unsigned k = fkey(s); kmn = k < kmn ? k : kmn; kmx = k > kmx ? k : kmx; } }
          if (hB1 > 64u) {
#pragma unroll
              for (int o = 1; o < 64; o <<= 1) { const unsigned a = __shfl_xor(kmn, o), c2 = __shfl_xor(kmx, o); kmn = a < kmn ? a : kmn; kmx = c2 > kmx ? c2 : kmx; }
              if (lane == 0) { __hip_atomic_fetch_min(&cnt[2], kmn, __ATOMIC_RELAXED, __HIP_MEMORY_SCOPE_WORKGROUP); __hip_atomic_fetch_max(&cnt[3], kmx, __ATOMIC_RELAXED, __HIP_MEMORY_SCOPE_WORKGROUP); } } }
        if (lane == 0 && par == 0) cnt[1] = hB1 > 64u ? 0u : 1u;
        for (int e = tid; e < G * NB1; e += NWAVES * 64) ((LAS unsigned*)(L + OFF_HIST))[e] = 0u;
        __syncthreads();
        if (hB1 <= 64u) {
            if (par == 0) { const int nc = (int)hB1; const int me = lane < nc ? (int)cand[lane] : 0; const unsigned mk = lane < nc ? fkey(sc[me]) : 0u; int rank = 0;
                for (int jn = 0; jn < nc; ++jn) { const int oe = (int)cand[jn]; const unsigned ok = fkey(sc[oe]); rank += (ok > mk || (ok == mk && oe < me)) ? 1 : 0; }
                if (lane < nc && rank < need) __hip_atomic_fetch_or(&bmp[me >> 5], 1u << (me & 31), __ATOMIC_RELAXED, __HIP_MEMORY_SCOPE_WORKGROUP); } }
        const bool any_fb = (cnt_all[1] + cnt_all[CNT_W + 1] + cnt_all[2 * CNT_W + 1] + cnt_all[3 * CNT_W + 1]) != (unsigned)G;
        if (any_fb) {
        unsigned kmin = cnt[2], kmax = cnt[3];
        bool done = hB1 <= 64u;
        for (int lev = 0; lev < 4; ++lev) {
            const unsigned width = kmax - kmin; const int bits = 32 - __builtin_clz(width | 1u);
            int sh = bits - 8; if (sh < 0) sh = 0;
            if (!done) for (int e = par * 64 + lane; e < n; e += 128) { const unsigned k = fkey(sc[e]); if (k >= kmin && k <= kmax) __hip_atomic_fetch_add(&hist[(k - kmin) >> sh], 1u, __ATOMIC_RELAXED, __HIP_MEMORY_SCOPE_WORKGROUP); }
            __syncthreads();
            unsigned B = 0, cgt = 0, hB = 0;
            if (!done) {
                const unsigned h0 = hist[4 * lane], h1 = hist[4 * lane + 1], h2 = hist[4 * lane + 2], h3 = hist[4 * lane + 3];
                unsigned suf = h0 + h1 + h2 + h3;
#pragma unroll
                for (int o = 1; o < 64; o <<= 1) { const unsigned v = __shfl_down(suf, o); if (lane + o < 64) suf += v; }
                const unsigned long long bal = __ballot(suf >= (unsigned)need);
                const int ls = 63 - __builtin_clzll(bal | 1ull);
                unsigned cum = suf - (h0 + h1 + h2 + h3), bb = 0, cg = 0, hb = 0;
                if (cum + h3 >= (unsigned)need) { bb = 3; cg = cum; hb = h3; }
                else if (cum + h3 + h2 >= (unsigned)need) { bb = 2; cg = cum + h3; hb = h2; }
                else if (cum + h3 + h2 + h1 >= (unsigned)need) { bb = 1; cg = cum + h3 + h2; hb = h1; }
                else { bb = 0; cg = cum + h3 + h2 + h1; hb = h0; }
                B = 4 * ls + __shfl(bb, ls); cgt = __shfl(cg, ls); hB = __shfl(hb, ls);
            }
            __syncthreads();
            if (!done) {
                const bool all_b = (cgt + hB == (unsigned)need);
                const bool ties = !all_b && sh == 0;
                for (int e = par * 64 + lane; e < n; e += 128) { const unsigned k = fkey(sc[e]);
                    if (k >= kmin && k <= kmax) { const unsigned bin = (k - kmin) >> sh;
                        if (bin > B || (all_b && bin == B)) { __hip_atomic_fetch_or(&bmp[e >> 5], 1u << (e & 31), __ATOMIC_RELAXED, __HIP_MEMORY_SCOPE_WORKGROUP); } } }
                if (ties) { if (par == 0) { int left = need - (int)cgt; const unsigned kk = kmin + B;
                        for (int e0 = 0; e0 < n && left > 0; e0 += 64) { const int e = e0 + lane; const bool eq = e < n && fkey(sc[e]) == kk;
                            const unsigned long long bq = __ballot(eq); const int before = __popcll(bq & ((1ull << lane) - 1ull));
                            if (eq && before < left) { __hip_atomic_fetch_or(&bmp[e >> 5], 1u << (e & 31), __ATOMIC_RELAXED, __HIP_MEMORY_SCOPE_WORKGROUP); }
                            left -= __popcll(bq); } }
                    done = true; }
                else if (all_b) done = true;
                else { need -= (int)cgt; const unsigned long long lo2 = (unsigned long long)kmin + ((unsigned long long)B << sh), hi2 = lo2 + ((1ull << sh) - 1ull);
                    kmin = (unsigned)lo2; kmax = hi2 < (unsigned long long)kmax ? (unsigned)hi2 : kmax; }
            }
            if (lane == 0 && par == 0) cnt[1] = done ? 1u : 0u;
            for (int e = tid; e < G * NB1; e += NWAVES * 64) ((LAS unsigned*)(L + OFF_HIST))[e] = 0u;
            __syncthreads();
            if (cnt_all[1] + cnt_all[CNT_W + 1] + cnt_all[2 * CNT_W + 1] + cnt_all[3 * CNT_W + 1] == (unsigned)G) break;
        }
        }
        __syncthreads();
        if (par == 0) {
            unsigned w0 = bmp[2 * lane], w1 = bmp[2 * lane + 1]; const int c = __popc(w0) + __popc(w1); int pre = c;
#pragma unroll
            for (int o = 1; o < 64; o <<= 1) { const int v = __shfl_up(pre, o); if (lane >= o) pre += v; }
            int pos = pre - c; unsigned short* so = SEL + row * 256;
            while (w0) { const int bb = __builtin_ctz(w0); w0 &= w0 - 1u; if (pos < 256) so[pos] = (unsigned short)(lane * 64 + bb); ++pos; }
            while (w1) { const int bb = __builtin_ctz(w1); w1 &= w1 - 1u; if (pos < 256) so[pos] = (unsigned short)(lane * 64 + 32 + bb); ++pos; }
        }
    }
}
#ifndef REP_GATHER
#define REP_GATHER 1
#endif
constexpr int DA_XOFF = 131072, DA_SOFF = DA_XOFF + 8192;
constexpr int DA_BOFF = DA_SOFF + 2048;
static_assert(DA_BOFF + 8192 <= RING_BYTES, "dsa attention LDS map");
__device__ __forceinline__ void dsa_attn_phase(Frame& F) {
    int tid_ = threadIdx.x; asm volatile("" : "+v"(tid_));
    const int tid = tid_, lane = tid & 63, w = __builtin_amdgcn_readfirstlane(tid >> 6), g = w >> 1, half = w & 1, fr = lane & 15, fq = lane >> 4;
    LAS unsigned char* cbuf = F.lds + RING_OFF + g * 32768; LAS unsigned char* xb = F.lds + RING_OFF + DA_XOFF + g * 2048;
    const bf16* CKVN = (const bf16*)(F.ws + WS_CKVN); const bf16* QLAT = (const bf16*)(F.ws + WS_QLAT); const unsigned short* SEL = (const unsigned short*)(F.ws + WS_SEL);
    bf16* OLAT = (bf16*)(F.ws + WS_OLAT); const float* tab = F.in[3];
    const int hh = fr < DSA_H ? fr : DSA_H - 1;
    constexpr float LOG2E = 1.4426950408889634f;
    const int q4 = (lane >> 2) & 3, p4 = lane & 3, keyl = 4 * fq + q4;
    LAS float* btab = (LAS float*)(F.lds + RING_OFF + DA_BOFF);
    for (int e = tid; e < 128 * 16; e += NWAVES * 64) { const int d = e >> 4, h_ = e & 15; btab[e] = tab[bucket(d) * 32 + 22 + (h_ < DSA_H ? h_ : DSA_H - 1)] * LOG2E; }
    const int per_x = F.G >= 8 ? F.G / 8 : 1, xcd = F.vcu / per_x, jx = F.vcu % per_x, nxb = F.G >= 8 ? 4 : F.G;
    for (int r8 = 0;; ++r8) {
        int b, t0;
        if (F.G >= 8 && F.G % 8 == 0) { const int gi = r8 * (nxb * per_x) + (xcd >> 1) * per_x + jx; if (gi >= T / 4) break; b = xcd & 1; t0 = T - 4 - 4 * gi; }
        else { const int gi = r8 * F.G + F.vcu; if (gi >= M / 4) break; b = gi & 1; t0 = T - 4 - 4 * (gi >> 1); }
        const int t = t0 + g, q = b * T + t, nsel = t + 1 < 256 ? t + 1 : 256;
        const int nmax = ((t0 + 4 < 256 ? t0 + 4 : 256) + 15) >> 4;
        bf16x8 ql[8];
#pragma unroll
        for (int ks = 0; ks < 8; ++ks) ql[ks] = __builtin_nontemporal_load((const GAS bf16x8*)(QLAT + (size_t)q * (DSA_H * KVL) + hh * KVL + half * 256 + 32 * ks + 8 * fq));
        f32x4 O[16];
#pragma unroll
        for (int ct = 0; ct < 16; ++ct) O[ct] = (f32x4){0.f, 0.f, 0.f, 0.f};
        float m_run = -1e30f, l_run = 0.f;
        const bf16* cb = CKVN + (size_t)b * T * KVL;
        const LAS unsigned short* srow = (const LAS unsigned short*)(F.lds + RING_OFF + DA_SOFF + g * 512);
        v2u selw; if (half == 0) selw = *(const GAS v2u*)(SEL + (size_t)q * 256 + lane * 4);
#define DA_RD128(dst, addr, off) asm volatile("ds_read_b128 %0, %1 offset:%2" : "=v"(dst) : "v"(addr), "i"(off) : "memory")
#define DA_RDTR(dst, addr, off) asm volatile("ds_read_b64_tr_b16 %0, %1 offset:%2" : "=v"(dst) : "v"(addr), "i"(off) : "memory")
#define DA_ISSUE(sv_, bf_) do { _Pragma("unroll") for (int k = 0; k < 8; ++k) { const int slot_ = half * 8 + k; const int idx_ = __builtin_amdgcn_readlane(sv_, slot_); \
        _Pragma("unroll") for (int rg_ = 0; rg_ < REP_GATHER; ++rg_) __builtin_amdgcn_global_load_lds((const GAS unsigned*)(cb + (size_t)idx_ * KVL + ((lane ^ slot_) & 63) * 8), (LAS unsigned*)(cbuf + (bf_) * 16384 + slot_ * 1024), 16, 0, 0); } } while (0)
        __syncthreads();
        if (half == 0) *(LAS v2u*)(F.lds + RING_OFF + DA_SOFF + g * 512 + lane * 8) = selw;
        __syncthreads();
        int selv = fr < nsel ? (int)srow[fr] : 0;
        DA_ISSUE(selv, 0);
        for (int c = 0; c < nmax; ++c) {
            const int cur = c & 1;
            asm volatile("s_waitcnt vmcnt(0)" ::: "memory");
            __builtin_amdgcn_s_barrier();
            asm volatile("" ::: "memory"); __builtin_amdgcn_sched_barrier(0);
            if (c + 1 < nmax) { const int slot = (c + 1) * 16 + fr; selv = slot < nsel ? (int)srow[slot] : 0; DA_ISSUE(selv, cur ^ 1); }
            const LAS unsigned char* buf = cbuf + cur * 16384;
            f32x4 s4 = (f32x4){0.f, 0.f, 0.f, 0.f};
            { bf16x8 af[8];
#pragma unroll
              for (int i4 = 0; i4 < 4; ++i4) { const unsigned sa = (unsigned)(size_t)(buf + fr * 1024 + half * 512 + (((4 * i4 + fq) ^ fr) << 4));
                  DA_RD128(af[i4], sa, 0); DA_RD128(af[4 + i4], sa, 256); }
              asm volatile("s_waitcnt lgkmcnt(0)" ::: "memory"); __builtin_amdgcn_sched_barrier(0);
#pragma unroll
              for (int ks = 0; ks < 8; ++ks) s4 = __builtin_amdgcn_mfma_f32_16x16x32_bf16(af[ks], ql[ks], s4, 0, 0, 0); }
            *(LAS f32x4*)(xb + half * 1024 + lane * 16) = s4;
            asm volatile("s_waitcnt lgkmcnt(0)" ::: "memory");
            __builtin_amdgcn_s_barrier();
            asm volatile("" ::: "memory"); __builtin_amdgcn_sched_barrier(0);
            s4 = s4 + *(const LAS f32x4*)(xb + (half ^ 1) * 1024 + lane * 16);
            float sv[4]; float cmax = -__builtin_inff();
#pragma unroll
            for (int r = 0; r < 4; ++r) { const int ks_ = 4 * fq + r; const bool valid = c * 16 + ks_ < nsel; const int idx = valid ? (int)srow[c * 16 + ks_] : 0;
                int dist = t - idx; dist = dist > 127 ? 127 : dist; const float bias = btab[dist * 16 + fr];
                sv[r] = valid ? s4[r] * (SCALE * LOG2E) + bias : -__builtin_inff(); cmax = fmaxf(cmax, sv[r]); }
            { auto r1 = __builtin_amdgcn_permlane16_swap(__float_as_uint(cmax), __float_as_uint(cmax), false, false); cmax = fmaxf(__uint_as_float(r1[0]), __uint_as_float(r1[1]));
              auto r2 = __builtin_amdgcn_permlane32_swap(__float_as_uint(cmax), __float_as_uint(cmax), false, false); cmax = fmaxf(__uint_as_float(r2[0]), __uint_as_float(r2[1])); }
            const bool grow = __any(cmax - m_run > 10.f);
            const float m_new = grow ? fmaxf(m_run, cmax) : m_run, alpha = grow ? __builtin_amdgcn_exp2f(m_run - m_new) : 1.f;
            float p[4], ps = 0.f;
#pragma unroll
            for (int r = 0; r < 4; ++r) { p[r] = __builtin_amdgcn_exp2f(sv[r] - m_new); ps += p[r]; }
            { auto r1 = __builtin_amdgcn_permlane16_swap(__float_as_uint(ps), __float_as_uint(ps), false, false); ps = __uint_as_float(r1[0]) + __uint_as_float(r1[1]);
              auto r2 = __builtin_amdgcn_permlane32_swap(__float_as_uint(ps), __float_as_uint(ps), false, false); ps = __uint_as_float(r2[0]) + __uint_as_float(r2[1]); }
            l_run = l_run * alpha + ps; m_run = m_new;
            if (grow) { float ar[4];
#pragma unroll
                for (int r = 0; r < 4; ++r) ar[r] = __shfl(alpha, 4 * fq + r);
#pragma unroll
                for (int ct = 0; ct < 16; ++ct)
#pragma unroll
                    for (int r = 0; r < 4; ++r) O[ct][r] *= ar[r]; }
            v2u pw; pw.x = pk2(p[0], p[1]); pw.y = pk2(p[2], p[3]);
            const s16x4 pa = __builtin_bit_cast(s16x4, pw);
            { const unsigned rb = (unsigned)(size_t)(buf + keyl * 1024 + half * 512 + (p4 & 1) * 8); s16x4 bvv[16];
#pragma unroll
              for (int i8 = 0; i8 < 8; ++i8) { const unsigned ad = rb + (((2 * i8 + (p4 >> 1)) ^ keyl) << 4);
                  DA_RDTR(bvv[i8], ad, 0); DA_RDTR(bvv[8 + i8], ad, 256); }
              asm volatile("s_waitcnt lgkmcnt(0)" ::: "memory"); __builtin_amdgcn_sched_barrier(0);
#pragma unroll
              for (int ct = 0; ct < 16; ++ct) O[ct] = __builtin_amdgcn_mfma_f32_16x16x16bf16_1k(pa, bvv[ct], O[ct], 0, 0, 0); }
        }
#undef DA_ISSUE
#undef DA_RD128
#undef DA_RDTR
        float rl[4];
#pragma unroll
        for (int r = 0; r < 4; ++r) rl[r] = 1.f / __shfl(l_run, 4 * fq + r);
        { LAS unsigned char* stg = cbuf + (nmax & 1) * 16384 + half * 8192;
          LAS unsigned char* wb = stg + (4 * fq * 256 + fr) * 2;
#pragma unroll
          for (int r = 0; r < 4; ++r) if (4 * fq + r < DSA_H) {
#pragma unroll
              for (int ct = 0; ct < 16; ++ct) *(LAS unsigned short*)(wb + r * 512 + ct * 32) = (unsigned short)f2bf(O[ct][r] * rl[r]); }
          asm volatile("s_waitcnt lgkmcnt(0)" ::: "memory");
#pragma unroll
          for (int i5 = 0; i5 < 5; ++i5) { const int e = i5 * 512 + lane * 8, hd = e >> 8, col = e & 255;
              __builtin_nontemporal_store(*(const LAS v4u*)(stg + i5 * 1024 + lane * 16), (GAS v4u*)(OLAT + (size_t)q * (DSA_H * KVL) + hd * KVL + half * 256 + col)); } }
    }
}


template <class P> __device__ __forceinline__ P* lnd(P* p) { asm volatile("" : "+s"(p)); return p; }
#ifndef REP_FA
#define REP_FA 1
#endif
#ifndef REP_DA
#define REP_DA 1
#endif
#ifndef REP_MS
#define REP_MS 1
#endif
#ifndef REP_TAIL
#define REP_TAIL 1
#endif
#ifndef REP_P0
#define REP_P0 1
#endif
#ifndef REP_PROJ
#define REP_PROJ 1
#endif
#ifndef REP_PREP
#define REP_PREP 1
#endif
#ifndef REP_SEL
#define REP_SEL 1
#endif
#ifndef REP_ATTN
#define REP_ATTN 1
#endif
#ifndef REP_POST
#define REP_POST 1
#endif
#ifndef REP_WO
#define REP_WO 1
#endif
#ifndef REP_LN
#define REP_LN 1
#endif
#ifndef REP_UP
#define REP_UP 1
#endif
#ifndef REP_DN
#define REP_DN 1
#endif
constexpr int PH_PER_LAYER = 10, N_PHASES = 1 + DEPTH * PH_PER_LAYER;
struct Args { const float* in[17]; float* out; unsigned char* ws; int ph_lo, ph_hi, li, pad; };
__global__ void __launch_bounds__(NWAVES * 64, 2) mk_fwd(Args args) {
    extern __shared__ __attribute__((aligned(16))) unsigned char lds[];
    Frame F;
    F.lds = (LAS unsigned char*)lds;
    F.MISC = (volatile LAS unsigned*)(F.lds + MISC_OFF);
    F.tid = threadIdx.x; F.lane = F.tid & 63; F.wave = __builtin_amdgcn_readfirstlane(F.tid >> 6);
    F.G = gridDim.x; { const int bx = blockIdx.x; F.vcu = (F.G % 8 == 0) ? (bx % 8) * (F.G / 8) + bx / 8 : bx; }
    F.ws = args.ws; F.ctl = (gu32*)(args.ws + WS_CTL); F.out = args.out;
#pragma unroll
    for (int i = 0; i < 17; ++i) F.in[i] = args.in[i];
    { int t0_ = F.tid; asm volatile("" : "+v"(t0_)); for (int u = t0_; u < (LDS_BYTES - LDSCTL_OFF) / 4; u += NWAVES * 64) ((LAS unsigned*)(F.lds + LDSCTL_OFF))[u] = 0u; }
    __syncthreads();
    XcdBarrier bar = xcd_barrier_post((unsigned*)(F.ctl + CW_BAR) + args.li * XCD_BAR_WORDS, F.MISC + 8);
    const int lo = args.ph_lo, hi = args.ph_hi;
#define IN(k) (lo <= (k) && (k) < hi)
#ifndef REP_BAR
#define REP_BAR 1
#endif
#define SEAM(k) do { if (IN(k) && IN((k) + 1)) { for (int rb_ = 0; rb_ < REP_BAR; ++rb_) xcd_barrier(bar); } } while (0)

    bf16* const XN = (bf16*)(F.ws + WS_XN); bf16* const PROJ = (bf16*)(F.ws + WS_PROJ); float* const TAIL = (float*)(F.ws + WS_TAIL);
    bf16* const Y = (bf16*)(F.ws + WS_Y); bf16* const Z = (bf16*)(F.ws + WS_Z); bf16* const HID = (bf16*)(F.ws + WS_HID);

    for (int rep_ = 0; rep_ < REP_P0; ++rep_) { if (IN(0)) { p0_prologue(F); }
    SEAM(0); }
    for (int l = 0; l < DEPTH; ++l) {
        const int pb = 1 + l * PH_PER_LAYER;
        for (int rep_ = 0; rep_ < REP_PROJ; ++rep_) { if (IN(pb + 0)) {
            pg8::Gemm g{lnd(XN), lnd(w_layer(F, l, 0)), M, DINM, DM}; pg8::StaticOrder S; S.init(M, DINM, F.G, (int)blockIdx.x);
            pg8::EpiBf16<0> E{lnd(PROJ), DINM};
            pg8::gemm_phase<pg8::EpiBf16<0>, pg8::StaticOrder, PG8_ALIGN, PG8_SP2>(F.lds + RING_OFF, g, S, E);
            for (int rt_ = 0; rt_ < REP_TAIL; ++rt_) tail_phase(F, lnd(XN), lnd(w_layer(F, l, 0) + (size_t)DINM * DM), lnd(TAIL));
        }
        SEAM(pb + 0); }
        for (int rep_ = 0; rep_ < REP_PREP; ++rep_) { if (IN(pb + 1)) { prep_phase(F, l); qlat_phase(F, l); }
        SEAM(pb + 1); }
        for (int rep_ = 0; rep_ < REP_SEL; ++rep_) { if (IN(pb + 2)) { for (int r2_ = 0; r2_ < REP_MS; ++r2_) moba_select_phase(F); dsa_select_phase(F); }
        SEAM(pb + 2); }
        for (int rep_ = 0; rep_ < REP_ATTN; ++rep_) { if (IN(pb + 3)) { for (int r2_ = 0; r2_ < REP_FA; ++r2_) { attn_phase(F); __syncthreads(); } for (int r2_ = 0; r2_ < REP_DA; ++r2_) { dsa_attn_phase(F); __syncthreads(); } }
        SEAM(pb + 3); }
        for (int rep_ = 0; rep_ < REP_POST; ++rep_) { if (IN(pb + 4)) { post_phase(F, l); dsa_out_phase(F, l); }
        SEAM(pb + 4); }
        for (int rep_ = 0; rep_ < REP_WO; ++rep_) { if (IN(pb + 5)) {
            pg8::Gemm g{lnd(Y), lnd(w_layer(F, l, 1)), M, DM, DM}; pg8::StaticOrder S; S.init(M, DM, F.G, (int)blockIdx.x);
            pg8::EpiResBf16 E{lnd(Z), lnd(XN), DM, ALPHA};
            pg8::gemm_phase<pg8::EpiResBf16, pg8::StaticOrder, PG8_ALIGN, PG8_SP2>(F.lds + RING_OFF, g, S, E);
        }
        SEAM(pb + 5); }
        for (int rep_ = 0; rep_ < REP_LN; ++rep_) { if (IN(pb + 6)) ln_phase(F, lnd(Z), lnd(F.in[11] + (size_t)l * DM), lnd(F.in[12] + (size_t)l * DM), nullptr, lnd(XN));
        SEAM(pb + 6); }
        for (int rep_ = 0; rep_ < REP_UP; ++rep_) { if (IN(pb + 7)) {
            pg8::Gemm g{lnd(XN), lnd(w_layer(F, l, 2)), M, DFF, DM}; pg8::StaticOrder S; S.init(M, DFF, F.G, (int)blockIdx.x);
            pg8::EpiBf16<1> E{lnd(HID), DFF};
            pg8::gemm_phase<pg8::EpiBf16<1>, pg8::StaticOrder, PG8_ALIGN, PG8_SP2>(F.lds + RING_OFF, g, S, E);
        }
        SEAM(pb + 7); }
        for (int rep_ = 0; rep_ < REP_DN; ++rep_) { if (IN(pb + 8)) {
            pg8::Gemm g{lnd(HID), lnd(w_layer(F, l, 3)), M, DM, DFF}; pg8::StaticOrder S; S.init(M, DM, F.G, (int)blockIdx.x);
            pg8::EpiResBf16 E{lnd(Z), lnd(XN), DM, ALPHA};
            pg8::gemm_phase<pg8::EpiResBf16, pg8::StaticOrder, PG8_ALIGN, PG8_SP2>(F.lds + RING_OFF, g, S, E);
        }
        SEAM(pb + 8); }
        for (int rep_ = 0; rep_ < REP_LN; ++rep_) { if (IN(pb + 9)) { const bool fin = (l == DEPTH - 1); ln_phase(F, lnd(Z), lnd(F.in[15] + (size_t)l * DM), lnd(F.in[16] + (size_t)l * DM), fin ? lnd(F.out) : nullptr, fin ? nullptr : lnd(XN)); }
        SEAM(pb + 9); }
    }
#undef IN
#undef SEAM
}


extern "C" void kernel_launch(void* const* d_in, const int* in_sizes, int n_in, void* d_out, int out_size, void* d_ws, size_t ws_size, hipStream_t stream) {
    static int grid = 0;
    if (grid == 0) {
        if (n_in != 17 || in_sizes[0] != M * DM || out_size != M * DM || ws_size < WS_END) { fprintf(stderr, "kernel_launch: unexpected shapes / workspace (n_in %d, ws %zu need %zu); nothing launched\n", n_in, ws_size, (size_t)WS_END); grid = -1; return; }
        int dev = 0, cus = 0, per_cu = 0;
        if (hipGetDevice(&dev) != hipSuccess || hipDeviceGetAttribute(&cus, hipDeviceAttributeMultiprocessorCount, dev) != hipSuccess) { grid = -1; return; }
        if (hipFuncSetAttribute((const void*)mk_fwd, hipFuncAttributeMaxDynamicSharedMemorySize, LDS_BYTES) != hipSuccess) { fprintf(stderr, "kernel_launch: hipFuncSetAttribute failed\n"); grid = -1; return; }
        if (hipOccupancyMaxActiveBlocksPerMultiprocessor(&per_cu, (const void*)mk_fwd, NWAVES * 64, LDS_BYTES) != hipSuccess || per_cu < 1)
            fprintf(stderr, "kernel_launch: note: occupancy query reports %d workgroups per CU\n", per_cu);
        (void)hipGetLastError();
        grid = cus;
    }
    if (grid < 0) return;
    (void)hipMemsetAsync((char*)d_ws + WS_CTL, 0, CTL_ZERO_BYTES, stream);
    Args a{};
    for (int i = 0; i < 17; ++i) a.in[i] = (const float*)d_in[i];
    a.out = (float*)d_out; a.ws = (unsigned char*)d_ws; a.ph_lo = 0; a.ph_hi = N_PHASES; a.li = 0; a.pad = 0;
    hipLaunchKernelGGL(mk_fwd, dim3(grid), dim3(NWAVES * 64), LDS_BYTES, stream, a);
    const hipError_t le = hipPeekAtLastError();
    if (le != hipSuccess) fprintf(stderr, "kernel_launch: launch failed: %s\n", hipGetErrorName(le));
}
```

Baseline: 7.952 ms.

## Cut register pressure in fused kernel and add static attention schedule

Drops the cached thread id, lane and input-pointer array from the per-block frame. Lanes are now recomputed with mbcnt, and input pointers are reloaded from the kernarg segment through opaque asm so they stay in scalar registers. The flash-attention slot size doubles for V, a constant attention scheduling table is added, and the manual ds_read/MFMA interleave in qkt is replaced with plain compiler-scheduled loads. The goal is to lower VGPR pressure and spills. In exchange the LDS footprint grows, and the hand-tuned load/MMA overlap in qkt may be lost.

```diff
diff --git a/kernel.hip b/kernel.hip
--- a/kernel.hip
+++ b/kernel.hip
@@ -72,9 +72,9 @@
 };
 
 template <class Epi, class Sched, bool ALIGN_EPI = false, bool SP2 = false>
-__device__ __forceinline__ void gemm_phase(PG8_LAS unsigned char* lds, const Gemm g, const Sched& S, const Epi& E) {
-    int tid_ = threadIdx.x; asm volatile("" : "+v"(tid_));
-    const int tid = tid_, wid = __builtin_amdgcn_readfirstlane(tid >> 6), lane = tid & 63, wr = wid >> 2, wc = wid & 3, fr = lane & 15, fq = lane >> 4;
+__device__ __forceinline__ void gemm_phase(PG8_LAS unsigned char* lds, const Gemm g, const Sched& S, const Epi& E, int wave_) {
+    int lane_; asm volatile("v_mbcnt_lo_u32_b32 %0, -1, 0\n\tv_mbcnt_hi_u32_b32 %0, -1, %0" : "=v"(lane_));
+    const int wid = wave_, lane = lane_, tid = wid * 64 + lane, wr = wid >> 2, wc = wid & 3, fr = lane & 15, fq = lane >> 4;
     const int K = g.K, nt = K / BK;
     unsigned voffA[2], voffB[2];
 #pragma unroll
@@ -260,6 +260,7 @@
 __device__ __forceinline__ float bflo(unsigned w) { return __builtin_bit_cast(float, w << 16); }
 __device__ __forceinline__ float bfhi(unsigned w) { return __builtin_bit_cast(float, w & 0xffff0000u); }
 
+__device__ __forceinline__ int lane_now() { int l; asm volatile("v_mbcnt_lo_u32_b32 %0, -1, 0\n\tv_mbcnt_hi_u32_b32 %0, -1, %0" : "=v"(l)); return l; }
 __constant__ unsigned char c_bucket[128] = {0, 1, 2, 3, 4, 5, 6, 7, 8, 9, 10, 11, 12, 13, 14, 15, 16, 16, 16, 17, 17, 18, 18, 18, 19, 19, 19, 20, 20, 20, 20, 21, 21, 21, 21, 22, 22, 22, 22, 22, 23, 23, 23, 23, 23, 23, 24, 24, 24, 24, 24, 24, 25, 25, 25, 25, 25, 25, 25, 26, 26, 26, 26, 26, 26, 26, 26, 27, 27, 27, 27, 27, 27, 27, 27, 27, 27, 28, 28, 28, 28, 28, 28, 28, 28, 28, 28, 29, 29, 29, 29, 29, 29, 29, 29, 29, 29, 29, 29, 30, 30, 30, 30, 30, 30, 30, 30, 30, 30, 30, 30, 30, 30, 31, 31, 31, 31, 31, 31, 31, 31, 31, 31, 31, 31, 31, 31, 31};
 __device__ __forceinline__ int bucket(int dist) { return dist < 0 ? 0 : (dist > 127 ? 31 : (int)c_bucket[dist]); }
 
@@ -281,12 +282,13 @@
 
 struct XcdBarrier {
     unsigned* bar; unsigned x;
+    int wave;
     volatile LAS unsigned* st;
 };
 
-__device__ __forceinline__ XcdBarrier xcd_barrier_post(unsigned* bar, volatile LAS unsigned* st) {
-    XcdBarrier b; b.bar = bar; b.x = xb_xcc_id(); b.st = st;
-    if (threadIdx.x == 0) (void)xb_add(&bar[XB_XCNT(b.x)], 1u);
+__device__ __forceinline__ XcdBarrier xcd_barrier_post(unsigned* bar, volatile LAS unsigned* st, int wave) {
+    XcdBarrier b; b.bar = bar; b.x = xb_xcc_id(); b.st = st; b.wave = wave;
+    if (wave == 0 && lane_now() == 0) (void)xb_add(&bar[XB_XCNT(b.x)], 1u);
     return b;
 }
 __device__ __forceinline__ void xcd_barrier_complete(unsigned* bar, unsigned x, unsigned& nloc, unsigned& nx) {
@@ -306,7 +308,7 @@
 __device__ __forceinline__ void xcd_barrier(const XcdBarrier& b) {
     asm volatile("s_waitcnt vmcnt(0)" ::: "memory");
     __syncthreads();
-    if (threadIdx.x == 0) {
+    if (b.wave == 0 && lane_now() == 0) {
         unsigned* bar = b.bar;
         __builtin_amdgcn_s_waitcnt(0);
         unsigned nloc = b.st[0], nx = b.st[1];
@@ -337,12 +339,17 @@
     LAS unsigned char* lds;
     volatile LAS unsigned* MISC;
     gu32* ctl;
-    int tid, lane, wave;
+    int wave;
     int vcu, G;
     unsigned char* ws;
-    const float* in[17];
-    float* out;
 };
+#define WSL(F) ws_opaque((F).ws)
+#define WAVE(F) int_opaque((F).wave)
+#define VCU(F) int_opaque((F).vcu)
+__device__ __forceinline__ int int_opaque(int v) { asm volatile("" : "+s"(v)); return v; }
+__device__ __forceinline__ unsigned char* ws_opaque(unsigned char* p) { asm volatile("" : "+s"(p)); return p; }
+typedef const __attribute__((address_space(4))) char* kseg_t;
+__device__ __forceinline__ const float* karg(int i) { kseg_t ka = (kseg_t)__builtin_amdgcn_kernarg_segment_ptr(); asm volatile("" : "+s"(ka)); return *(const float* const __attribute__((address_space(4)))*)(ka + 8 * i); }
 __device__ __forceinline__ float wave_sum(float v) {
 #pragma unroll
     for (int o = 1; o < 64; o <<= 1) v += __shfl_xor(v, o);
@@ -384,32 +391,32 @@
 }
 __device__ __forceinline__ bf16* w_layer(Frame& F, int l, int which) {
     const size_t o = WS_W + (size_t)l * SZ_WL + (which == 0 ? 0 : which == 1 ? SZ_WIN : which == 2 ? SZ_WIN + SZ_WO : SZ_WIN + SZ_WO + SZ_WUP);
-    return (bf16*)(F.ws + o);
+    return (bf16*)(WSL(F) + o);
 }
 __device__ __forceinline__ void p0_prologue(Frame& F) {
-    int lane = F.lane; asm volatile("" : "+v"(lane));
-    LAS float* scr = (LAS float*)(F.lds + RING_OFF + F.wave * 16384);
-    const int gw = F.vcu * NWAVES + F.wave, NGW = F.G * NWAVES;
+    const int lane = lane_now();
+    const int w_ = WAVE(F); LAS float* scr = (LAS float*)(F.lds + RING_OFF + w_ * 16384);
+    const int gw = VCU(F) * NWAVES + w_, NGW = F.G * NWAVES;
     constexpr int I_IN = (DM / 64) * (DIN / 32), I_O = (DM / 64) * (DM / 32), I_UP = (DM / 64) * (DFF / 32), I_DN = (DFF / 64) * (DM / 32), I_UV = (KVL / 64) * (HD / 32) * DSA_H;
     constexpr int PER_L = I_IN + I_O + I_UP + I_DN + I_UV, NITEMS = DEPTH * PER_L;
     for (int it = gw; it < NITEMS; it += NGW) {
         const int l = it / PER_L; int r = it - l * PER_L;
-        if (r < I_IN) { p0_transpose_item(F.in[4] + (size_t)l * DM * DIN, DM, DIN, w_layer(F, l, 0), 0, scr, r, lane); continue; } r -= I_IN;
-        if (r < I_O) { p0_transpose_item(F.in[10] + (size_t)l * DM * DM, DM, DM, w_layer(F, l, 1), 0, scr, r, lane); continue; } r -= I_O;
-        if (r < I_UP) { p0_transpose_item(F.in[13] + (size_t)l * DM * DFF, DM, DFF, w_layer(F, l, 2), 0, scr, r, lane); continue; } r -= I_UP;
-        if (r < I_DN) { p0_transpose_item(F.in[14] + (size_t)l * DFF * DM, DFF, DM, w_layer(F, l, 3), 0, scr, r, lane); continue; } r -= I_DN;
+        if (r < I_IN) { p0_transpose_item(karg(4) + (size_t)l * DM * DIN, DM, DIN, w_layer(F, l, 0), 0, scr, r, lane); continue; } r -= I_IN;
+        if (r < I_O) { p0_transpose_item(karg(10) + (size_t)l * DM * DM, DM, DM, w_layer(F, l, 1), 0, scr, r, lane); continue; } r -= I_O;
+        if (r < I_UP) { p0_transpose_item(karg(13) + (size_t)l * DM * DFF, DM, DFF, w_layer(F, l, 2), 0, scr, r, lane); continue; } r -= I_UP;
+        if (r < I_DN) { p0_transpose_item(karg(14) + (size_t)l * DFF * DM, DFF, DM, w_layer(F, l, 3), 0, scr, r, lane); continue; } r -= I_DN;
         { const int h = r / ((KVL / 64) * (HD / 32)), rr = r % ((KVL / 64) * (HD / 32));
-          p0_transpose_item(F.in[9] + ((size_t)l * DSA_H + h) * KVL * HD, KVL, HD, (bf16*)(F.ws + WS_WUVT) + ((size_t)l * DSA_H + h) * HD * KVL, 0, scr, rr, lane); }
-    }
-    { const GAS f32x4* src = (const GAS f32x4*)F.in[8]; GAS v2u* dst = (GAS v2u*)(F.ws + WS_WUK); const int n4 = DEPTH * DSA_H * KVL * HD / 4;
+          p0_transpose_item(karg(9) + ((size_t)l * DSA_H + h) * KVL * HD, KVL, HD, (bf16*)(WSL(F) + WS_WUVT) + ((size_t)l * DSA_H + h) * HD * KVL, 0, scr, rr, lane); }
+    }
+    { const GAS f32x4* src = (const GAS f32x4*)karg(8); GAS v2u* dst = (GAS v2u*)(WSL(F) + WS_WUK); const int n4 = DEPTH * DSA_H * KVL * HD / 4;
       for (int i = gw * 64 + lane; i < n4; i += NGW * 64) { const f32x4 v = src[i]; v2u o; o.x = pk2(v.x, v.y); o.y = pk2(v.z, v.w); dst[i] = o; } }
-    for (int m = gw; m < M; m += NGW) ln_row<false>(lane, F.in[0] + (size_t)m * DM, F.in[1], F.in[2], nullptr, (bf16*)(F.ws + WS_XN) + (size_t)m * DM);
+    for (int m = gw; m < M; m += NGW) ln_row<false>(lane, karg(0) + (size_t)m * DM, karg(1), karg(2), nullptr, (bf16*)(WSL(F) + WS_XN) + (size_t)m * DM);
 }
 __device__ __forceinline__ void tail_phase(Frame& F, const bf16* XN, const bf16* WT, float* TAIL) {
     LAS float* part = (LAS float*)(F.lds + RING_OFF);
-    int lane = F.lane; asm volatile("" : "+v"(lane));
-    const int w = F.wave, fr = lane & 15, fq = lane >> 4;
-    for (int unit = F.vcu; unit < M / 32; unit += F.G) {
+    const int lane = lane_now();
+    const int w = WAVE(F), fr = lane & 15, fq = lane >> 4;
+    for (int unit = VCU(F); unit < M / 32; unit += F.G) {
         const int m0 = unit * 32;
         f32x4 acc[2][6];
 #pragma unroll
@@ -436,7 +443,7 @@
 #pragma unroll
                 for (int r = 0; r < 4; ++r) part[(w * 32 + i * 16 + fq * 4 + r) * 96 + j * 16 + fr] = acc[i][j][r];
         __syncthreads();
-        for (int o = F.tid; o < 32 * 96; o += NWAVES * 64) { float s = 0.f;
+        for (int o = w * 64 + lane; o < 32 * 96; o += NWAVES * 64) { float s = 0.f;
 #pragma unroll
             for (int ww = 0; ww < 8; ++ww) s += part[ww * 32 * 96 + o];
             TAIL[(size_t)m0 * 96 + o] = s; }
@@ -444,16 +451,18 @@
     }
 }
 __device__ __forceinline__ void ln_phase(Frame& F, const bf16* Z, const float* g, const float* b, float* Fout, bf16* Xout) {
-    int lane = F.lane; asm volatile("" : "+v"(lane));
-    const int gw = F.vcu * NWAVES + F.wave, NGW = F.G * NWAVES;
+    const int lane = lane_now();
+    const int gw = VCU(F) * NWAVES + WAVE(F), NGW = F.G * NWAVES;
     for (int m = gw; m < M; m += NGW) ln_row<true>(lane, Z + (size_t)m * DM, g, b, Fout ? Fout + (size_t)m * DM : nullptr, Xout ? Xout + (size_t)m * DM : nullptr);
 }
+
+__constant__ unsigned short c_attn_sched[256][4] = {{660,132,65535,65535},{661,133,65535,65535},{662,134,65535,65535},{663,135,65535,65535},{664,136,65535,65535},{665,137,65535,65535},{666,138,65535,65535},{667,139,65535,65535},{668,140,65535,65535},{669,141,65535,65535},{670,142,65535,65535},{671,143,65535,65535},{672,144,65535,65535},{673,145,65535,65535},{674,146,65535,65535},{675,147,65535,65535},{676,148,65535,65535},{677,149,65535,65535},{678,150,65535,65535},{679,151,65535,65535},{680,152,65535,65535},{681,153,65535,65535},{682,154,65535,65535},{683,155,65535,65535},{616,196,65535,65535},{617,197,65535,65535},{618,198,65535,65535},{619,199,65535,65535},{620,288,65535,65535},{621,289,65535,65535},{622,290,65535,65535},{623,291,65535,65535},{624,292,65535,65535},{625,293,65535,65535},{626,294,65535,65535},{627,295,65535,65535},{628,296,65535,65535},{629,297,65535,65535},{630,298,65535,65535},{631,299,65535,65535},{632,300,65535,65535},{633,301,65535,65535},{634,302,65535,65535},{635,303,65535,65535},{636,304,65535,65535},{637,305,65535,65535},{638,306,65535,65535},{639,307,65535,65535},{572,348,65535,65535},{573,349,65535,65535},{574,350,65535,65535},{575,351,65535,65535},{576,176,28,65535},{577,177,29,65535},{578,178,30,65535},{579,179,31,65535},{580,180,32,65535},{581,181,33,65535},{582,182,34,65535},{583,183,35,65535},{584,184,36,65535},{585,185,37,65535},{586,186,38,65535},{587,187,39,65535},{588,188,40,65535},{589,189,41,65535},{590,190,42,65535},{591,191,43,65535},{592,192,65535,65535},{593,193,65535,65535},{594,194,65535,65535},{595,195,65535,65535},{528,388,65535,65535},{529,389,65535,65535},{530,390,65535,65535},{531,391,65535,65535},{532,392,65535,65535},{533,393,65535,65535},{534,394,65535,65535},{535,395,65535,65535},{536,332,12,65535},{537,333,13,65535},{538,334,14,65535},{539,335,15,65535},{540,336,16,65535},{541,337,17,65535},{542,338,18,65535},{543,339,19,65535},{544,340,20,65535},{545,341,21,65535},{546,342,22,65535},{547,343,23,65535},{548,344,24,65535},{549,345,25,65535},{550,346,26,65535},{551,347,27,65535},{484,232,128,65535},{485,233,129,65535},{486,234,130,65535},{487,235,131,65535},{488,236,68,65535},{489,237,69,65535},{490,238,70,65535},{491,239,71,65535},{492,240,72,65535},{493,241,73,65535},{494,242,74,65535},{495,243,75,65535},{496,376,76,65535},{497,377,77,65535},{498,378,78,65535},{499,379,79,65535},{500,380,80,65535},{501,381,81,65535},{502,382,82,65535},{503,383,83,65535},{504,384,84,65535},{505,385,85,65535},{506,386,86,65535},{507,387,87,65535},{440,428,48,65535},{441,429,49,65535},{442,430,50,65535},{443,431,51,65535},{444,432,52,65535},{445,433,53,65535},{446,434,54,65535},{447,435,55,65535},{448,436,56,65535},{449,437,57,65535},{450,438,58,65535},{451,439,59,65535},{452,220,244,65535},{453,221,245,65535},{454,222,246,65535},{455,223,247,65535},{456,224,248,65535},{457,225,249,65535},{458,226,250,65535},{459,227,251,65535},{460,228,252,65535},{461,229,253,65535},{462,230,254,65535},{463,231,255,65535},{684,276,60,65535},{685,277,61,65535},{686,278,62,65535},{687,279,63,65535},{688,280,64,65535},{689,281,65,65535},{690,282,66,65535},{691,283,67,65535},{692,284,112,65535},{693,285,113,65535},{694,286,114,65535},{695,287,115,65535},{696,420,216,65535},{697,421,217,65535},{698,422,218,65535},{699,423,219,65535},{700,424,88,65535},{701,425,89,65535},{702,426,90,65535},{703,427,91,65535},{396,516,0,65535},{397,517,1,65535},{398,518,2,65535},{399,519,3,65535},{400,520,4,65535},{401,521,5,65535},{402,522,6,65535},{403,523,7,65535},{404,524,8,65535},{405,525,9,65535},{406,526,10,65535},{407,527,11,65535},{408,464,92,65535},{409,465,93,65535},{410,466,94,65535},{411,467,95,65535},{412,468,96,65535},{413,469,97,65535},{414,470,98,65535},{415,471,99,65535},{416,472,100,65535},{417,473,101,65535},{418,474,102,65535},{419,475,103,65535},{640,476,104,65535},{641,477,105,65535},{642,478,106,65535},{643,479,107,65535},{644,480,108,65535},{645,481,109,65535},{646,482,110,65535},{647,483,111,65535},{648,264,256,65535},{649,265,257,65535},{650,266,258,65535},{651,267,259,65535},{652,268,260,65535},{653,269,261,65535},{654,270,262,65535},{655,271,263,65535},{656,272,200,65535},{657,273,201,65535},{658,274,202,65535},{659,275,203,65535},{596,320,156,65535},{597,321,157,65535},{598,322,158,65535},{599,323,159,65535},{600,324,160,65535},{601,325,161,65535},{602,326,162,65535},{603,327,163,65535},{604,328,164,65535},{605,329,165,65535},{606,330,166,65535},{607,331,167,65535},{608,508,168,65535},{609,509,169,65535},{610,510,170,65535},{611,511,171,65535},{612,512,172,65535},{613,513,173,65535},{614,514,174,65535},{615,515,175,65535},{352,560,116,65535},{353,561,117,65535},{354,562,118,65535},{355,563,119,65535},{356,564,120,65535},{357,565,121,65535},{358,566,122,65535},{359,567,123,65535},{360,568,124,65535},{361,569,125,65535},{362,570,126,65535},{363,571,127,65535},{364,308,204,65535},{365,309,205,65535},{366,310,206,65535},{367,311,207,65535},{368,312,208,65535},{369,313,209,65535},{370,314,210,65535},{371,315,211,65535},{372,316,212,65535},{373,317,213,65535},{374,318,214,65535},{375,319,215,65535},{552,556,44,65535},{553,557,45,65535},{554,558,46,65535},{555,559,47,65535}};
 
 
 namespace fa {
 constexpr int NW = 8, QBLK = 32, KVBLK = 64, QB = NW * QBLK, D = 128;
 constexpr int SHM_V = KVBLK * D * 2, SHM_K = KVBLK * D * 2;
-constexpr int NSLOT = 3, SLOT = SHM_K + SHM_V;
+constexpr int NSLOT = 3, SLOT = SHM_K + 2 * SHM_V;
 constexpr int OFF_RING = 0, OFF_WS = OFF_RING + NSLOT * SLOT, OFF_BT = OFF_WS + NW * 64 * 4, BT_PAD = 96, BT_N = BT_PAD + 256, LDS_BYTES = OFF_BT + BT_N * 4;
 constexpr float THR = 8.f;
 #define KSWZ(row, colB) ((row) * 256 + ((colB) ^ (((row) & 7) << 4)))
@@ -467,14 +476,12 @@
 __device__ __forceinline__ void bias_mask_tile(f32x16& p0, f32x16& p1, int dq, const LAS float* bt) {
     const float NEG = -__builtin_inff();
     const LAS float* b = bt + BT_PAD + dq - 59;
-    float b0[16], b1[16];
-#pragma unroll
-    for (int r = 0; r < 16; ++r) { const int c = (r & 3) + 8 * (r >> 2); b0[r] = b[59 - c]; b1[r] = b[59 - c - 32]; }
 #pragma unroll
     for (int r = 0; r < 16; ++r) {
         const int c = (r & 3) + 8 * (r >> 2);
-        p0[r] = (dq - c) >= 0 ? p0[r] + b0[r] : NEG;
-        p1[r] = (dq - c - 32) >= 0 ? p1[r] + b1[r] : NEG;
+        const float v0 = b[59 - c], v1 = b[59 - c - 32];
+        p0[r] = (dq - c) >= 0 ? p0[r] + v0 : NEG;
+        p1[r] = (dq - c - 32) >= 0 ? p1[r] + v1 : NEG;
     }
 }
 __device__ __forceinline__ void partialSM(f32x16& p0, f32x16& p1, float& m_reg, float& alpha, float bc) {
@@ -512,23 +519,17 @@
     PK4(p0, 0, pa0); PK4(p0, 8, pa1); PK4(p1, 0, pa2); PK4(p1, 8, pa3);
 #undef PK4
 }
-#define FA_RD128(dst, addr, off) asm volatile("ds_read_b128 %0, %1 offset:%2" : "=v"(dst) : "v"(addr), "i"(off) : "memory")
 __device__ __forceinline__ void qkt(f32x16& p0, f32x16& p1, const LAS char* Kb, int r32, int hi, const bf16x8* qr) {
     p0 = f32x16{}; p1 = f32x16{};
-    unsigned kb[4];
-#pragma unroll
-    for (int dd = 0; dd < 4; ++dd) kb[dd] = (unsigned)(size_t)(Kb + KSWZ(r32, (dd * 16 + hi * 8) * 2));
-    bf16x8 a0[4], a1[4], c0[4], c1[4];
-#pragma unroll
-    for (int dd = 0; dd < 4; ++dd) { FA_RD128(a0[dd], kb[dd], 0); FA_RD128(a1[dd], kb[dd], 32 * 256); }
-#pragma unroll
-    for (int dd = 0; dd < 4; ++dd) { FA_RD128(c0[dd], kb[dd], 128); FA_RD128(c1[dd], kb[dd], 128 + 32 * 256); }
-    asm volatile("s_waitcnt lgkmcnt(8)" ::: "memory"); SBAR();
-#pragma unroll
-    for (int dd = 0; dd < 4; ++dd) { p0 = __builtin_amdgcn_mfma_f32_32x32x16_bf16(a0[dd], qr[dd], p0, 0, 0, 0); p1 = __builtin_amdgcn_mfma_f32_32x32x16_bf16(a1[dd], qr[dd], p1, 0, 0, 0); }
-    asm volatile("s_waitcnt lgkmcnt(0)" ::: "memory"); SBAR();
-#pragma unroll
-    for (int dd = 0; dd < 4; ++dd) { p0 = __builtin_amdgcn_mfma_f32_32x32x16_bf16(c0[dd], qr[4 + dd], p0, 0, 0, 0); p1 = __builtin_amdgcn_mfma_f32_32x32x16_bf16(c1[dd], qr[4 + dd], p1, 0, 0, 0); }
+    const LAS char* kb[4];
+#pragma unroll
+    for (int dd = 0; dd < 4; ++dd) kb[dd] = Kb + KSWZ(r32, (dd * 16 + hi * 8) * 2);
+#pragma unroll
+    for (int d0 = 0; d0 < 8; ++d0) { const LAS char* a = kb[d0 & 3] + (d0 >> 2) * 128;
+        const bf16x8 b0 = *(const LAS bf16x8*)a;
+        const bf16x8 b1 = *(const LAS bf16x8*)(a + 32 * 256);
+        p0 = __builtin_amdgcn_mfma_f32_32x32x16_bf16(b0, qr[d0], p0, 0, 0, 0);
+        p1 = __builtin_amdgcn_mfma_f32_32x32x16_bf16(b1, qr[d0], p1, 0, 0, 0); }
 }
 __device__ __forceinline__ void pv_tile(f32x16* o, int vb0, bf16x8 pa0, bf16x8 pa1, bf16x8 pa2, bf16x8 pa3) {
 #define TRRD(dst, off) asm volatile("ds_read_b64_tr_b16 %0, %1 offset:%2" : "=&v"(dst) : "v"(vb0), "i"(off) : "memory")
@@ -544,11 +545,10 @@
 #undef TRRD
 }
 
-template <bool MOBA>
+template <bool MOBA, int VW>
 __device__ __forceinline__ void unit(LAS unsigned char* lds, const bf16* Q, const bf16* K, const bf16* V, bf16* O, int ldq, int ldk, int ldv, int ldo, int P0,
-                                     const float* biascol, const unsigned* mmask, int mstride) {
-    int tid_ = threadIdx.x; asm volatile("" : "+v"(tid_));
-    const int tid = tid_, wid = __builtin_amdgcn_readfirstlane(tid >> 6), lane = tid & 63, r32 = lane & 31, hi = lane >> 5;
+                                     const float* biascol, const unsigned* mmask, int mstride, int wave) {
+    const int wid = wave, lane = lane_now(), tid = wid * 64 + lane, r32 = lane & 31, hi = lane >> 5;
     LAS float* wsf = (LAS float*)(lds + OFF_WS) + wid * 64; LAS float* li_l = wsf; LAS float* al_l = wsf + 32;
     LAS float* bt = (LAS float*)(lds + OFF_BT);
     const float bfar = biascol[31 * 32] * (1.f / SCALE);
@@ -556,27 +556,24 @@
     const int qlo = P0 + wid * QBLK, qm = qlo + r32 - 4 * hi;
     const int own = P0 >> 8;
     unsigned mw = 0u; if (MOBA) mw = mmask[(size_t)(qlo + r32) * mstride];
-    float m_reg = -1e30f, l_reg = 0.f; f32x16 o[4] = {};
+    float m_reg = -1e30f, l_reg = 0.f; f32x16 o[4 * VW] = {};
     const int vrb = v_rd_base(lane);
     bf16x8 qr[8];
 #pragma unroll
     for (int d0 = 0; d0 < 8; ++d0) qr[d0] = *(const GAS bf16x8*)(Q + (size_t)(qlo + r32) * ldq + d0 * 16 + hi * 8);
-    int ksrc[2], vsrc[2];
-#pragma unroll
-    for (int jj = 0; jj < 2; ++jj) { const int j = 2 * wid + jj, row = 4 * j + (lane >> 4); ksrc[jj] = row * ldk + (((lane & 15) ^ (row & 7)) << 3);
-        const int s = 2 * j + (lane >> 5), kk = (s >> 2) * 8 + ((lane & 31) >> 2), c = (s & 3) * 32 + (lane & 3) * 8, key = (kk & ~0xC) | ((kk & 4) << 1) | ((kk & 8) >> 1);
-        vsrc[jj] = key * ldv + c; }
 #define FA_ISSUE(t_) do { const int sl_ = (t_) % NSLOT; const bf16* kt_ = K + (size_t)((t_) * KVBLK) * ldk; const bf16* vt_ = V + (size_t)((t_) * KVBLK) * ldv; \
-        _Pragma("unroll") for (int jj = 0; jj < 2; ++jj) { \
-            __builtin_amdgcn_global_load_lds((const GAS unsigned*)(kt_ + ksrc[jj]), (LAS unsigned*)(lds + OFF_RING + sl_ * SLOT + (2 * wid + jj) * 1024), 16, 0, 0); \
-            __builtin_amdgcn_global_load_lds((const GAS unsigned*)(vt_ + vsrc[jj]), (LAS unsigned*)(lds + OFF_RING + sl_ * SLOT + SHM_K + (2 * wid + jj) * 1024), 16, 0, 0); } } while (0)
+        int ln_ = lane; asm volatile("" : "+v"(ln_));     \
+        _Pragma("unroll") for (int jj = 0; jj < 2; ++jj) { const int j_ = 2 * wid + jj, row_ = 4 * j_ + (ln_ >> 4), ks_ = row_ * ldk + (((ln_ & 15) ^ (row_ & 7)) << 3); \
+            const int s_ = 2 * j_ + (ln_ >> 5), kk_ = (s_ >> 2) * 8 + ((ln_ & 31) >> 2), c_ = (s_ & 3) * 32 + (ln_ & 3) * 8, key_ = (kk_ & ~0xC) | ((kk_ & 4) << 1) | ((kk_ & 8) >> 1), vs_ = key_ * ldv + c_; \
+            __builtin_amdgcn_global_load_lds((const GAS unsigned*)(kt_ + ks_), (LAS unsigned*)(lds + OFF_RING + sl_ * SLOT + (2 * wid + jj) * 1024), 16, 0, 0); \
+            _Pragma("unroll") for (int vh_ = 0; vh_ < VW; ++vh_) __builtin_amdgcn_global_load_lds((const GAS unsigned*)(vt_ + vs_ + vh_ * 128), (LAS unsigned*)(lds + OFF_RING + sl_ * SLOT + SHM_K + vh_ * SHM_V + (2 * wid + jj) * 1024), 16, 0, 0); } } while (0)
     __syncthreads();
     for (int i = tid; i < BT_N; i += NW * 64) { const int d = i - BT_PAD; bt[i] = biascol[bucket(d < 0 ? 0 : d) * 32] * (1.f / SCALE); }
     asm volatile("s_waitcnt vmcnt(0) lgkmcnt(0)" ::: "memory");
     FA_ISSUE(0); if (NT > 1) FA_ISSUE(1);
     for (int t = 0; t < NT; ++t) {
         const int kb = t * KVBLK; const LAS unsigned char* slot = lds + OFF_RING + (t % NSLOT) * SLOT;
-        if (t + 1 < NT) asm volatile("s_waitcnt vmcnt(4)" ::: "memory"); else asm volatile("s_waitcnt vmcnt(0)" ::: "memory");
+        if (t + 1 < NT) { if (VW == 2) asm volatile("s_waitcnt vmcnt(6)" ::: "memory"); else asm volatile("s_waitcnt vmcnt(4)" ::: "memory"); } else asm volatile("s_waitcnt vmcnt(0)" ::: "memory");
         __builtin_amdgcn_s_barrier();
         asm volatile("" ::: "memory"); SBAR();
         if (t + 2 < NT) FA_ISSUE(t + 2);
@@ -591,11 +588,12 @@
         finishSM(p0, p1, alpha, l_reg, pa0, pa1, pa2, pa3);
         if (__any(alpha < 1.f)) { if (hi == 0) al_l[r32] = alpha; asm volatile("s_waitcnt lgkmcnt(0)" ::: "memory");
 #pragma unroll
-            for (int d_ = 0; d_ < 4; ++d_)
+            for (int d_ = 0; d_ < 4 * VW; ++d_)
 #pragma unroll
                 for (int r = 0; r < 16; ++r) o[d_][r] *= al_l[crow(r, hi)]; }
         SBAR();
         pv_tile(o, (int)(unsigned)(size_t)(slot + SHM_K) + vrb, pa0, pa1, pa2, pa3);
+        if (VW == 2) pv_tile(o + 4, (int)(unsigned)(size_t)(slot + SHM_K + SHM_V) + vrb, pa0, pa1, pa2, pa3);
         }
     }
 #undef FA_ISSUE
@@ -604,7 +602,7 @@
 #pragma unroll
     for (int r = 0; r < 16; ++r) { const int orow = crow(r, hi); const float rl = __builtin_amdgcn_rcpf(li_l[orow]);
 #pragma unroll
-        for (int d0 = 0; d0 < 4; ++d0) { const float v = o[d0][r] * rl; const float vn = __shfl_xor(v, 1);
+        for (int d0 = 0; d0 < 4 * VW; ++d0) { const float v = o[d0][r] * rl; const float vn = __shfl_xor(v, 1);
             if ((r32 & 1) == 0) *(GAS unsigned*)(Ow + (size_t)orow * ldo + d0 * 32 + r32) = cvtpk(v, vn); } }
 }
 #undef KSWZ
@@ -615,11 +613,11 @@
 __device__ __forceinline__ float lambda_init_of(int l) { return l == 0 ? 0.2f : 0.35550906759096925f; }
 
 __device__ __forceinline__ void prep_phase(Frame& F, int l) {
-    int lane = F.lane; asm volatile("" : "+v"(lane));
-    const int gw = F.vcu * NWAVES + F.wave, NGW = F.G * NWAVES;
-    const bf16* PROJ = (const bf16*)(F.ws + WS_PROJ); const float* TAIL = (const float*)(F.ws + WS_TAIL);
-    bf16* CKVN = (bf16*)(F.ws + WS_CKVN); bf16* KI = (bf16*)(F.ws + WS_KI); float* WI = (float*)(F.ws + WS_WI); float* KMEAN = (float*)(F.ws + WS_KMEAN);
-    const float* kvg = F.in[7] + (size_t)l * KVL;
+    const int lane = lane_now();
+    const int wv_ = WAVE(F), gw = VCU(F) * NWAVES + wv_, NGW = F.G * NWAVES;
+    const bf16* PROJ = (const bf16*)(WSL(F) + WS_PROJ); const float* TAIL = (const float*)(WSL(F) + WS_TAIL);
+    bf16* CKVN = (bf16*)(WSL(F) + WS_CKVN); bf16* KI = (bf16*)(WSL(F) + WS_KI); float* WI = (float*)(WSL(F) + WS_WI); float* KMEAN = (float*)(WSL(F) + WS_KMEAN);
+    const float* kvg = karg(7) + (size_t)l * KVL;
     const f32x4 g0 = *(const GAS f32x4*)(kvg + lane * 8), g1 = *(const GAS f32x4*)(kvg + lane * 8 + 4);
     for (int m = gw; m < M; m += NGW) {
         const v4u cw = *(const GAS v4u*)(PROJ + (size_t)m * DINM + O_CKV + lane * 8);
@@ -637,18 +635,18 @@
         if (lane < 32) WI[(size_t)m * 32 + lane] = TAIL[(size_t)m * NTAIL + 64 + lane] * (0.17677669529663687f * 0.125f);
     }
     { LAS float* red = (LAS float*)(F.lds + RING_OFF);
-      for (int it = F.vcu; it < NB * MOBA_H * 16; it += F.G) {
+      for (int it = VCU(F); it < NB * MOBA_H * 16; it += F.G) {
         const int n = it & 15, bh = it >> 4, b = bh / MOBA_H, h = bh % MOBA_H;
-        const bf16* kp = PROJ + (size_t)(b * T + n * 256 + F.wave * 32) * DINM + O_MK + h * HD + 2 * lane; unsigned wq[32];
+        const bf16* kp = PROJ + (size_t)(b * T + n * 256 + wv_ * 32) * DINM + O_MK + h * HD + 2 * lane; unsigned wq[32];
 #pragma unroll
         for (int j = 0; j < 32; ++j) wq[j] = *(const GAS unsigned*)(kp + (size_t)j * DINM);
         float s0 = 0.f, s1 = 0.f;
 #pragma unroll
         for (int j = 0; j < 32; ++j) { s0 += bflo(wq[j]); s1 += bfhi(wq[j]); }
         __syncthreads();
-        red[F.wave * 128 + 2 * lane] = s0; red[F.wave * 128 + 2 * lane + 1] = s1;
+        red[wv_ * 128 + 2 * lane] = s0; red[wv_ * 128 + 2 * lane + 1] = s1;
         __syncthreads();
-        if (F.wave == 0) { float a0 = 0.f, a1 = 0.f;
+        if (wv_ == 0) { float a0 = 0.f, a1 = 0.f;
 #pragma unroll
             for (int ww = 0; ww < 8; ++ww) { a0 += red[ww * 128 + 2 * lane]; a1 += red[ww * 128 + 2 * lane + 1]; }
             KMEAN[(size_t)it * HD + 2 * lane] = a0 * (1.f / 256.f); KMEAN[(size_t)it * HD + 2 * lane + 1] = a1 * (1.f / 256.f); }
@@ -660,9 +658,9 @@
     return v;
 }
 __device__ __forceinline__ void moba_select_phase(Frame& F) {
-    int lane = F.lane; asm volatile("" : "+v"(lane));
-    const int gw = F.vcu * NWAVES + F.wave, NGW = F.G * NWAVES, n = lane >> 2, part = lane & 3;
-    const bf16* PROJ = (const bf16*)(F.ws + WS_PROJ); const float* KMEAN = (const float*)(F.ws + WS_KMEAN); unsigned* MMASK = (unsigned*)(F.ws + WS_MMASK);
+    const int lane = lane_now();
+    const int wv_ = WAVE(F), gw = VCU(F) * NWAVES + wv_, NGW = F.G * NWAVES, n = lane >> 2, part = lane & 3;
+    const bf16* PROJ = (const bf16*)(WSL(F) + WS_PROJ); const float* KMEAN = (const float*)(WSL(F) + WS_KMEAN); unsigned* MMASK = (unsigned*)(WSL(F) + WS_MMASK);
     for (int m4 = gw; m4 < M / 4; m4 += NGW) {
         const int m0 = m4 * 4, b = m0 / T, own = (m0 % T) >> 8;
         for (int h = 0; h < MOBA_H; ++h) {
@@ -692,30 +690,33 @@
     }
 }
 __device__ __forceinline__ void attn_phase(Frame& F) {
-    const bf16* PROJ = (const bf16*)(F.ws + WS_PROJ); bf16* DIFFO = (bf16*)(F.ws + WS_DIFFO); bf16* Y = (bf16*)(F.ws + WS_Y);
-    const unsigned* MMASK = (const unsigned*)(F.ws + WS_MMASK); const float* tab = F.in[3];
-    constexpr int PER_QB = NB * (DIFF_H * 4 + MOBA_H), NU = 16 * PER_QB;
+    const bf16* PROJ = (const bf16*)(WSL(F) + WS_PROJ); bf16* DIFFO = (bf16*)(WSL(F) + WS_DIFFO); bf16* Y = (bf16*)(WSL(F) + WS_Y);
+    const unsigned* MMASK = (const unsigned*)(WSL(F) + WS_MMASK); const float* tab = karg(3);
+    constexpr int ND = NB * DIFF_H * 2, PER_QB = ND + NB * MOBA_H, NU = 16 * PER_QB;
+    const int vcu_ = VCU(F), wave_ = WAVE(F);
     for (int r = 0;; ++r) {
-        const int i = r * F.G + ((r & 1) ? F.G - 1 - F.vcu : F.vcu); if (i >= NU) break;
+        int i;
+        if (F.G == 256) { if (r >= 4) break; const int id = (int)c_attn_sched[vcu_][r]; if (id == 0xFFFF) break; i = (15 - id / PER_QB) * PER_QB + id % PER_QB; }
+        else { i = r * F.G + ((r & 1) ? F.G - 1 - vcu_ : vcu_); if (i >= NU) break; }
         const int qb = 15 - i / PER_QB, j = i % PER_QB, P0 = qb * 256;
-        if (j < NB * DIFF_H * 4) {
-            const int b = j / (DIFF_H * 4), vh = j % (DIFF_H * 4), h = vh >> 2, mp = (vh >> 1) & 1, half = vh & 1;
+        if (j < ND) {
+            const int b = j / (DIFF_H * 2), vh = j % (DIFF_H * 2), h = vh >> 1, mp = vh & 1;
             const bf16* base = PROJ + (size_t)(b * T) * DINM;
-            fa::unit<false>(F.lds + RING_OFF, base + O_DQ + h * 256 + mp * 128, base + O_DK + h * 256 + mp * 128, base + O_DV + h * 256 + half * 128,
-                            DIFFO + (size_t)(b * T) * (DIFF_H * 512) + (h * 2 + mp) * 256 + half * 128, DINM, DINM, DINM, DIFF_H * 512, P0, tab + h * 2 + mp, nullptr, 0);
+            fa::unit<false, 2>(F.lds + RING_OFF, base + O_DQ + h * 256 + mp * 128, base + O_DK + h * 256 + mp * 128, base + O_DV + h * 256,
+                               DIFFO + (size_t)(b * T) * (DIFF_H * 512) + (h * 2 + mp) * 256, DINM, DINM, DINM, DIFF_H * 512, P0, tab + h * 2 + mp, nullptr, 0, wave_);
         } else {
-            const int jj = j - NB * DIFF_H * 4, b = jj / MOBA_H, h = jj % MOBA_H;
+            const int jj = j - ND, b = jj / MOBA_H, h = jj % MOBA_H;
             const bf16* base = PROJ + (size_t)(b * T) * DINM;
-            fa::unit<true>(F.lds + RING_OFF, base + O_MQ + h * HD, base + O_MK + h * HD, base + O_MV + h * HD, Y + (size_t)(b * T) * DM + 1536 + h * HD, DINM, DINM, DINM, DM, P0,
-                           tab + 12 + h, MMASK + (size_t)(b * T) * MOBA_H + h, MOBA_H);
+            fa::unit<true, 1>(F.lds + RING_OFF, base + O_MQ + h * HD, base + O_MK + h * HD, base + O_MV + h * HD, Y + (size_t)(b * T) * DM + 1536 + h * HD, DINM, DINM, DINM, DM, P0,
+                              tab + 12 + h, MMASK + (size_t)(b * T) * MOBA_H + h, MOBA_H, wave_);
         }
     }
 }
 __device__ __forceinline__ void post_phase(Frame& F, int l) {
-    int lane = F.lane; asm volatile("" : "+v"(lane));
-    const int gw = F.vcu * NWAVES + F.wave, NGW = F.G * NWAVES;
-    const bf16* DIFFO = (const bf16*)(F.ws + WS_DIFFO); bf16* Y = (bf16*)(F.ws + WS_Y);
-    const float* lv = F.in[5] + (size_t)l * 512; const float* sg = F.in[6] + (size_t)l * 256;
+    const int lane = lane_now();
+    const int wv_ = WAVE(F), gw = VCU(F) * NWAVES + wv_, NGW = F.G * NWAVES;
+    const bf16* DIFFO = (const bf16*)(WSL(F) + WS_DIFFO); bf16* Y = (bf16*)(WSL(F) + WS_Y);
+    const float* lv = karg(5) + (size_t)l * 512; const float* sg = karg(6) + (size_t)l * 256;
     const float e1 = wave_sum(lv[lane] * lv[128 + lane] + lv[64 + lane] * lv[192 + lane]), e2 = wave_sum(lv[256 + lane] * lv[384 + lane] + lv[320 + lane] * lv[448 + lane]);
     const float li = lambda_init_of(l), lam = expf(e1) - expf(e2) + li;
     const f32x4 g = *(const GAS f32x4*)(sg + lane * 4);
@@ -762,16 +763,16 @@
             *(GAS v2u*)(C + (size_t)(i * 16 + fr) * ldc + j * 16 + 4 * fq) = o; }
 }
 __device__ __forceinline__ void qlat_phase(Frame& F, int l) {
-    int lane = F.lane; asm volatile("" : "+v"(lane));
-    const int gw = F.vcu * NWAVES + F.wave, NGW = F.G * NWAVES;
-    const bf16* PROJ = (const bf16*)(F.ws + WS_PROJ); const bf16* WUK = (const bf16*)(F.ws + WS_WUK) + (size_t)l * DSA_H * KVL * HD; bf16* QLAT = (bf16*)(F.ws + WS_QLAT);
+    const int lane = lane_now();
+    const int gw = VCU(F) * NWAVES + WAVE(F), NGW = F.G * NWAVES;
+    const bf16* PROJ = (const bf16*)(WSL(F) + WS_PROJ); const bf16* WUK = (const bf16*)(WSL(F) + WS_WUK) + (size_t)l * DSA_H * KVL * HD; bf16* QLAT = (bf16*)(WSL(F) + WS_QLAT);
     for (int wu = gw; wu < (M / 32) * DSA_H * 4; wu += NGW) { const int tt = wu / (DSA_H * 4), rem = wu % (DSA_H * 4), h = rem >> 2, cg = rem & 3;
         sg_unit<HD>(PROJ + (size_t)(tt * 32) * DINM + O_CQ + h * HD, DINM, WUK + ((size_t)h * KVL + cg * 128) * HD, QLAT + (size_t)(tt * 32) * (DSA_H * KVL) + h * KVL + cg * 128, DSA_H * KVL, lane); }
 }
 __device__ __forceinline__ void dsa_out_phase(Frame& F, int l) {
-    int lane = F.lane; asm volatile("" : "+v"(lane));
-    const int gw = F.vcu * NWAVES + F.wave, NGW = F.G * NWAVES;
-    const bf16* OLAT = (const bf16*)(F.ws + WS_OLAT); const bf16* WUVT = (const bf16*)(F.ws + WS_WUVT) + (size_t)l * DSA_H * HD * KVL; bf16* Y = (bf16*)(F.ws + WS_Y);
+    const int lane = lane_now();
+    const int gw = VCU(F) * NWAVES + WAVE(F), NGW = F.G * NWAVES;
+    const bf16* OLAT = (const bf16*)(WSL(F) + WS_OLAT); const bf16* WUVT = (const bf16*)(WSL(F) + WS_WUVT) + (size_t)l * DSA_H * HD * KVL; bf16* Y = (bf16*)(WSL(F) + WS_Y);
     for (int wu = gw; wu < (M / 32) * DSA_H; wu += NGW) { const int tt = wu / DSA_H, h = wu % DSA_H;
         sg_unit<KVL>(OLAT + (size_t)(tt * 32) * (DSA_H * KVL) + h * KVL, DSA_H * KVL, WUVT + (size_t)h * HD * KVL, Y + (size_t)(tt * 32) * DM + 2816 + h * HD, DM, lane); }
 }
@@ -788,16 +789,15 @@
 }
 __device__ __forceinline__ void dsa_select_phase(Frame& F) {
     using namespace dsa;
-    int tid_ = threadIdx.x; asm volatile("" : "+v"(tid_));
-    const int tid = tid_, lane = tid & 63, w = __builtin_amdgcn_readfirstlane(tid >> 6), g = w >> 1, par = w & 1, r32 = lane & 31, hi = lane >> 5;
+    const int lane = lane_now(), w = WAVE(F), tid = w * 64 + lane, g = w >> 1, par = w & 1, r32 = lane & 31, hi = lane >> 5;
     LAS unsigned char* L = F.lds + RING_OFF;
     LAS float* sc = (LAS float*)(L + OFF_SC) + g * 4096; LAS unsigned* hist = (LAS unsigned*)(L + OFF_HIST) + g * NB1;
     LAS unsigned* bmp = (LAS unsigned*)(L + OFF_SEL) + g * 128; LAS unsigned* cnt = (LAS unsigned*)(L + OFF_CNT) + g * CNT_W;
     LAS unsigned* cnt_all = (LAS unsigned*)(L + OFF_CNT);
-    const bf16* PROJ = (const bf16*)(F.ws + WS_PROJ); const bf16* KI = (const bf16*)(F.ws + WS_KI); const float* WI = (const float*)(F.ws + WS_WI); unsigned short* SEL = (unsigned short*)(F.ws + WS_SEL);
-    constexpr int NGRP = M / G;
+    const bf16* PROJ = (const bf16*)(WSL(F) + WS_PROJ); const bf16* KI = (const bf16*)(WSL(F) + WS_KI); const float* WI = (const float*)(WSL(F) + WS_WI); unsigned short* SEL = (unsigned short*)(WSL(F) + WS_SEL);
+    constexpr int NGRP = M / G; const int vcu_ = VCU(F);
     for (int rr = 0;; ++rr) {
-        const int i = rr * F.G + ((rr & 1) ? F.G - 1 - F.vcu : F.vcu); if (i >= NGRP) break;
+        const int i = rr * F.G + ((rr & 1) ? F.G - 1 - vcu_ : vcu_); if (i >= NGRP) break;
         const int b = i & 1, t0 = T - G - G * (i >> 1), t = t0 + g; const size_t row = (size_t)b * T + t;
         if (t0 + G - 1 < 256) {
             if (par == 0) { const unsigned e = lane * 4; v2u o; o.x = e | ((e + 1) << 16); o.y = (e + 2) | ((e + 3) << 16); *(GAS v2u*)(SEL + row * 256 + lane * 4) = o; }
@@ -866,7 +866,7 @@
 #pragma unroll
           for (int q = 15; q >= 0; --q) { if (!found) { if (cum + hh[q] >= 256u) { bb = q; cg = cum; hb = hh[q]; found = true; } else cum += hh[q]; } }
           B1 = 16 * ls + __shfl(bb, ls); need = 256 - (int)__shfl(cg, ls); hB1 = __shfl(hb, ls); }
-        if (lane == 0 && par == 0) { cnt[2] = 0xFFFFFFFFu; cnt[3] = 0u; }
+        if (lane == 0 && par == 0) { unsigned z_ = 0u; asm volatile("" : "+v"(z_)); cnt[2] = ~z_; cnt[3] = z_; }
         __syncthreads();
         LAS unsigned short* cand = (LAS unsigned short*)(cnt + 8);
         { unsigned kmn = 0xFFFFFFFFu, kmx = 0u;
@@ -950,21 +950,20 @@
 constexpr int DA_BOFF = DA_SOFF + 2048;
 static_assert(DA_BOFF + 8192 <= RING_BYTES, "dsa attention LDS map");
 __device__ __forceinline__ void dsa_attn_phase(Frame& F) {
-    int tid_ = threadIdx.x; asm volatile("" : "+v"(tid_));
-    const int tid = tid_, lane = tid & 63, w = __builtin_amdgcn_readfirstlane(tid >> 6), g = w >> 1, half = w & 1, fr = lane & 15, fq = lane >> 4;
+    const int lane = lane_now(), w = WAVE(F), tid = w * 64 + lane, g = w >> 1, half = w & 1, fr = lane & 15, fq = lane >> 4;
     LAS unsigned char* cbuf = F.lds + RING_OFF + g * 32768; LAS unsigned char* xb = F.lds + RING_OFF + DA_XOFF + g * 2048;
-    const bf16* CKVN = (const bf16*)(F.ws + WS_CKVN); const bf16* QLAT = (const bf16*)(F.ws + WS_QLAT); const unsigned short* SEL = (const unsigned short*)(F.ws + WS_SEL);
-    bf16* OLAT = (bf16*)(F.ws + WS_OLAT); const float* tab = F.in[3];
+    const bf16* CKVN = (const bf16*)(WSL(F) + WS_CKVN); const bf16* QLAT = (const bf16*)(WSL(F) + WS_QLAT); const unsigned short* SEL = (const unsigned short*)(WSL(F) + WS_SEL);
+    bf16* OLAT = (bf16*)(WSL(F) + WS_OLAT); const float* tab = karg(3);
     const int hh = fr < DSA_H ? fr : DSA_H - 1;
     constexpr float LOG2E = 1.4426950408889634f;
     const int q4 = (lane >> 2) & 3, p4 = lane & 3, keyl = 4 * fq + q4;
     LAS float* btab = (LAS float*)(F.lds + RING_OFF + DA_BOFF);
     for (int e = tid; e < 128 * 16; e += NWAVES * 64) { const int d = e >> 4, h_ = e & 15; btab[e] = tab[bucket(d) * 32 + 22 + (h_ < DSA_H ? h_ : DSA_H - 1)] * LOG2E; }
-    const int per_x = F.G >= 8 ? F.G / 8 : 1, xcd = F.vcu / per_x, jx = F.vcu % per_x, nxb = F.G >= 8 ? 4 : F.G;
+    const int vcu_ = VCU(F), per_x = F.G >= 8 ? F.G / 8 : 1, xcd = vcu_ / per_x, jx = vcu_ % per_x, nxb = F.G >= 8 ? 4 : F.G;
     for (int r8 = 0;; ++r8) {
         int b, t0;
         if (F.G >= 8 && F.G % 8 == 0) { const int gi = r8 * (nxb * per_x) + (xcd >> 1) * per_x + jx; if (gi >= T / 4) break; b = xcd & 1; t0 = T - 4 - 4 * gi; }
-        else { const int gi = r8 * F.G + F.vcu; if (gi >= M / 4) break; b = gi & 1; t0 = T - 4 - 4 * (gi >> 1); }
+        else { const int gi = r8 * F.G + vcu_; if (gi >= M / 4) break; b = gi & 1; t0 = T - 4 - 4 * (gi >> 1); }
         const int t = t0 + g, q = b * T + t, nsel = t + 1 < 256 ? t + 1 : 256;
         const int nmax = ((t0 + 4 < 256 ? t0 + 4 : 256) + 15) >> 4;
         bf16x8 ql[8];
@@ -1108,14 +1107,12 @@
     Frame F;
     F.lds = (LAS unsigned char*)lds;
     F.MISC = (volatile LAS unsigned*)(F.lds + MISC_OFF);
-    F.tid = threadIdx.x; F.lane = F.tid & 63; F.wave = __builtin_amdgcn_readfirstlane(F.tid >> 6);
+    F.wave = __builtin_amdgcn_readfirstlane((int)threadIdx.x >> 6);
     F.G = gridDim.x; { const int bx = blockIdx.x; F.vcu = (F.G % 8 == 0) ? (bx % 8) * (F.G / 8) + bx / 8 : bx; }
-    F.ws = args.ws; F.ctl = (gu32*)(args.ws + WS_CTL); F.out = args.out;
-#pragma unroll
-    for (int i = 0; i < 17; ++i) F.in[i] = args.in[i];
-    { int t0_ = F.tid; asm volatile("" : "+v"(t0_)); for (int u = t0_; u < (LDS_BYTES - LDSCTL_OFF) / 4; u += NWAVES * 64) ((LAS unsigned*)(F.lds + LDSCTL_OFF))[u] = 0u; }
+    F.ws = args.ws; F.ctl = (gu32*)(args.ws + WS_CTL);
+    { for (int u = F.wave * 64 + lane_now(); u < (LDS_BYTES - LDSCTL_OFF) / 4; u += NWAVES * 64) ((LAS unsigned*)(F.lds + LDSCTL_OFF))[u] = 0u; }
     __syncthreads();
-    XcdBarrier bar = xcd_barrier_post((unsigned*)(F.ctl + CW_BAR) + args.li * XCD_BAR_WORDS, F.MISC + 8);
+    XcdBarrier bar = xcd_barrier_post((unsigned*)(F.ctl + CW_BAR) + args.li * XCD_BAR_WORDS, F.MISC + 8, F.wave);
     const int lo = args.ph_lo, hi = args.ph_hi;
 #define IN(k) (lo <= (k) && (k) < hi)
 #ifndef REP_BAR
@@ -1123,8 +1120,12 @@
 #endif
 #define SEAM(k) do { if (IN(k) && IN((k) + 1)) { for (int rb_ = 0; rb_ < REP_BAR; ++rb_) xcd_barrier(bar); } } while (0)
 
-    bf16* const XN = (bf16*)(F.ws + WS_XN); bf16* const PROJ = (bf16*)(F.ws + WS_PROJ); float* const TAIL = (float*)(F.ws + WS_TAIL);
-    bf16* const Y = (bf16*)(F.ws + WS_Y); bf16* const Z = (bf16*)(F.ws + WS_Z); bf16* const HID = (bf16*)(F.ws + WS_HID);
+#define XN ((bf16*)(WSL(F) + WS_XN))
+#define PROJ ((bf16*)(WSL(F) + WS_PROJ))
+#define TAIL ((float*)(WSL(F) + WS_TAIL))
+#define Y ((bf16*)(WSL(F) + WS_Y))
+#define Z ((bf16*)(WSL(F) + WS_Z))
+#define HID ((bf16*)(WSL(F) + WS_HID))
 
     for (int rep_ = 0; rep_ < REP_P0; ++rep_) { if (IN(0)) { p0_prologue(F); }
     SEAM(0); }
@@ -1133,7 +1134,7 @@
         for (int rep_ = 0; rep_ < REP_PROJ; ++rep_) { if (IN(pb + 0)) {
             pg8::Gemm g{lnd(XN), lnd(w_layer(F, l, 0)), M, DINM, DM}; pg8::StaticOrder S; S.init(M, DINM, F.G, (int)blockIdx.x);
             pg8::EpiBf16<0> E{lnd(PROJ), DINM};
-            pg8::gemm_phase<pg8::EpiBf16<0>, pg8::StaticOrder, PG8_ALIGN, PG8_SP2>(F.lds + RING_OFF, g, S, E);
+            pg8::gemm_phase<pg8::EpiBf16<0>, pg8::StaticOrder, PG8_ALIGN, PG8_SP2>(F.lds + RING_OFF, g, S, E, WAVE(F));
             for (int rt_ = 0; rt_ < REP_TAIL; ++rt_) tail_phase(F, lnd(XN), lnd(w_layer(F, l, 0) + (size_t)DINM * DM), lnd(TAIL));
         }
         SEAM(pb + 0); }
@@ -1148,28 +1149,34 @@
         for (int rep_ = 0; rep_ < REP_WO; ++rep_) { if (IN(pb + 5)) {
             pg8::Gemm g{lnd(Y), lnd(w_layer(F, l, 1)), M, DM, DM}; pg8::StaticOrder S; S.init(M, DM, F.G, (int)blockIdx.x);
             pg8::EpiResBf16 E{lnd(Z), lnd(XN), DM, ALPHA};
-            pg8::gemm_phase<pg8::EpiResBf16, pg8::StaticOrder, PG8_ALIGN, PG8_SP2>(F.lds + RING_OFF, g, S, E);
+            pg8::gemm_phase<pg8::EpiResBf16, pg8::StaticOrder, PG8_ALIGN, PG8_SP2>(F.lds + RING_OFF, g, S, E, WAVE(F));
         }
         SEAM(pb + 5); }
-        for (int rep_ = 0; rep_ < REP_LN; ++rep_) { if (IN(pb + 6)) ln_phase(F, lnd(Z), lnd(F.in[11] + (size_t)l * DM), lnd(F.in[12] + (size_t)l * DM), nullptr, lnd(XN));
+        for (int rep_ = 0; rep_ < REP_LN; ++rep_) { if (IN(pb + 6)) ln_phase(F, lnd(Z), lnd(karg(11) + (size_t)l * DM), lnd(karg(12) + (size_t)l * DM), nullptr, lnd(XN));
         SEAM(pb + 6); }
         for (int rep_ = 0; rep_ < REP_UP; ++rep_) { if (IN(pb + 7)) {
             pg8::Gemm g{lnd(XN), lnd(w_layer(F, l, 2)), M, DFF, DM}; pg8::StaticOrder S; S.init(M, DFF, F.G, (int)blockIdx.x);
             pg8::EpiBf16<1> E{lnd(HID), DFF};
-            pg8::gemm_phase<pg8::EpiBf16<1>, pg8::StaticOrder, PG8_ALIGN, PG8_SP2>(F.lds + RING_OFF, g, S, E);
+            pg8::gemm_phase<pg8::EpiBf16<1>, pg8::StaticOrder, PG8_ALIGN, PG8_SP2>(F.lds + RING_OFF, g, S, E, WAVE(F));
         }
         SEAM(pb + 7); }
         for (int rep_ = 0; rep_ < REP_DN; ++rep_) { if (IN(pb + 8)) {
             pg8::Gemm g{lnd(HID), lnd(w_layer(F, l, 3)), M, DM, DFF}; pg8::StaticOrder S; S.init(M, DM, F.G, (int)blockIdx.x);
             pg8::EpiResBf16 E{lnd(Z), lnd(XN), DM, ALPHA};
-            pg8::gemm_phase<pg8::EpiResBf16, pg8::StaticOrder, PG8_ALIGN, PG8_SP2>(F.lds + RING_OFF, g, S, E);
+            pg8::gemm_phase<pg8::EpiResBf16, pg8::StaticOrder, PG8_ALIGN, PG8_SP2>(F.lds + RING_OFF, g, S, E, WAVE(F));
         }
         SEAM(pb + 8); }
-        for (int rep_ = 0; rep_ < REP_LN; ++rep_) { if (IN(pb + 9)) { const bool fin = (l == DEPTH - 1); ln_phase(F, lnd(Z), lnd(F.in[15] + (size_t)l * DM), lnd(F.in[16] + (size_t)l * DM), fin ? lnd(F.out) : nullptr, fin ? nullptr : lnd(XN)); }
+        for (int rep_ = 0; rep_ < REP_LN; ++rep_) { if (IN(pb + 9)) { const bool fin = (l == DEPTH - 1); ln_phase(F, lnd(Z), lnd(karg(15) + (size_t)l * DM), lnd(karg(16) + (size_t)l * DM), fin ? lnd((float*)karg(17)) : nullptr, fin ? nullptr : lnd(XN)); }
         SEAM(pb + 9); }
     }
 #undef IN
 #undef SEAM
+#undef XN
+#undef PROJ
+#undef TAIL
+#undef Y
+#undef Z
+#undef HID
 }
 
 
```

New measurement: 7.787 ms. 1.02x faster.
